# Kernel optimization log

Hardware: AMD Instinct MI355X
Metric: run time of the kernel (lower is better)

Reference implementation:

```python
"""Hybrid diffusion / flow-matching backbone: DEPTH layers of one trunk.

Each layer has two adaLN-modulated pre-RMSNorm sub-layers.
  1. A parallel-branch token mixer. One combined input projection feeds three branches:
     (A) bidirectional gated linear attention (GLA, chunked, low-rank data-dependent decay);
     (B) grouped-query softmax attention with per-head RMS-normalised q/k and 2-D axial rotary
         positions on latent tokens, swept in 128-query blocks;
     (C) centred width-4 depthwise conv followed by a bidirectional RG-LRU.
     Each branch is projected to D_MODEL, the branches are merged with per-channel sigmoid gates
     computed from the normalised input, and one output projection follows.
  2. A dense SwiGLU FFN.
The context sequence is an un-noised prefix that uses the same weights. It is modulated by
SiLU(c_ctx) instead of SiLU(c) and reads only context tokens. Latent tokens read all latent
and all context tokens: the context K/V are appended in the softmax, and the GLA / RG-LRU
latent scans start from the final context state of their own direction.

Inputs:  x (BATCH, SEQ, D_MODEL), c (BATCH, D_MODEL), ctx (BATCH, CTX_LEN, D_MODEL), c_ctx (D_MODEL,),
         per-layer weights stacked along a leading DEPTH axis.
Output:  latent stream (BATCH, SEQ, D_MODEL) after the final RMSNorm.
"""
import jax
import jax.numpy as jnp
from jax import lax
import numpy as np

D_MODEL = 2048
BATCH = 4
SEQ = 2048
DEPTH = 4

GRID_W = 64
CTX_LEN = 256
NORM_EPS = 1e-6
N_MOD = 6

GLA_HEADS = 4
GLA_DK = D_MODEL // 2
GLA_DV = D_MODEL
GLA_HDK = GLA_DK // GLA_HEADS
GLA_HDV = GLA_DV // GLA_HEADS
GLA_RANK = 16
GLA_GATE_NORM = 16.0
GLA_CHUNK = 64

ATT_HEADS = 16
ATT_KV_HEADS = 4
ATT_HD = 128
ATT_GROUP = ATT_HEADS // ATT_KV_HEADS
ATT_Q = ATT_HEADS * ATT_HD
ATT_KV = ATT_KV_HEADS * ATT_HD
Q_BLOCK = 128
ROPE_THETA = 10000.0
ROPE_AXIS_PAIRS = ATT_HD // 4

LRU_W = D_MODEL
LRU_BLOCKS = 16
LRU_BS = LRU_W // LRU_BLOCKS
LRU_C = 8.0
CONV_W = 4
CONV_LEFT = 2

N_BRANCH = 3
FFN_HIDDEN = -(-8 * D_MODEL // (3 * 256)) * 256

SPLITS = (GLA_DK, GLA_DK, GLA_DV, GLA_DV, 2 * GLA_RANK, ATT_Q, ATT_KV, ATT_KV, LRU_W, LRU_W, N_BRANCH * D_MODEL)
N_IN = sum(SPLITS)


def rmsnorm(x, g):
    xf = x.astype(jnp.float32)
    y = xf * lax.rsqrt(jnp.mean(xf * xf, axis=-1, keepdims=True) + NORM_EPS)
    return (y * g.astype(jnp.float32)).astype(x.dtype)


def modulate(x, shift, scale):
    return x * (1 + scale) + shift


def split_cols(p):
    return jnp.split(p, np.cumsum(SPLITS)[:-1].tolist(), axis=-1)


def flip(z):
    return jnp.flip(z, axis=1)


def axial_rope(n_tokens):
    '''cos/sin tables (T, ATT_HD/2): first half of the rotary pairs encode the row, second half the column.'''
    rows = n_tokens // GRID_W
    row = jnp.repeat(jnp.arange(rows, dtype=jnp.float32), GRID_W)
    col = jnp.tile(jnp.arange(GRID_W, dtype=jnp.float32), rows)
    inv = ROPE_THETA ** (-jnp.arange(ROPE_AXIS_PAIRS, dtype=jnp.float32) / ROPE_AXIS_PAIRS)
    ang = jnp.concatenate([row[:, None] * inv, col[:, None] * inv], axis=-1)
    return jnp.cos(ang), jnp.sin(ang)


def apply_rope(x, cos, sin):
    c_ = cos[None, :, None, :].astype(x.dtype)
    s_ = sin[None, :, None, :].astype(x.dtype)
    x1, x2 = x[..., 0::2], x[..., 1::2]
    return jnp.stack([x1 * c_ - x2 * s_, x1 * s_ + x2 * c_], axis=-1).reshape(x.shape)


def gla_scan(q, k, v, log_a, s0):
    '''One directional chunked GLA pass.
    q, k, log_a: (B, T, H, DK); v: (B, T, H, DV); s0: (B, H, DK, DV) float32.
    S_t = diag(a_t) S_{t-1} + k_t^T v_t ; o_t = q_t S_t.  Returns (o (B,T,H,DV), S_T).'''
    B, T, H, _ = q.shape
    n = T // GLA_CHUNK

    def chunks(z):
        return z.astype(jnp.float32).reshape(B, n, GLA_CHUNK, H, z.shape[-1]).transpose(1, 0, 3, 2, 4)

    qc, kc, vc, gc = chunks(q), chunks(k), chunks(v), chunks(log_a)
    b = jnp.cumsum(gc, axis=3)
    b_last = b[:, :, :, -1:, :]
    q_dec = qc * jnp.exp(b)
    k_dec = kc * jnp.exp(b_last - b)
    lower = jnp.tril(jnp.ones((GLA_CHUNK, GLA_CHUNK), dtype=bool))
    att = jnp.einsum('nbhid,nbhjd->nbhij', q_dec, kc * jnp.exp(-b))
    att = jnp.where(lower, att, 0.0)
    o_intra = jnp.einsum('nbhij,nbhjv->nbhiv', att, vc)

    def step(s, xs):
        qd, kd, vv, dl = xs
        o = jnp.einsum('bhid,bhdv->bhiv', qd, s)
        s = s * dl[:, :, 0, :, None] + jnp.einsum('bhjd,bhjv->bhdv', kd, vv)
        return s, o

    s_fin, o_inter = lax.scan(step, s0, (q_dec, k_dec, vc, jnp.exp(b_last)))
    o = (o_intra + o_inter).transpose(1, 0, 3, 2, 4).reshape(B, T, H, v.shape[-1])
    return o.astype(v.dtype), s_fin


def gla_prep(q, k, v, dec, w_decay, b_decay):
    B, T, _ = q.shape
    la = jax.nn.log_sigmoid(
        jnp.einsum('btnr,nrk->btnk', dec.reshape(B, T, 2, GLA_RANK).astype(jnp.float32), w_decay.astype(jnp.float32))
        + b_decay.astype(jnp.float32)) / GLA_GATE_NORM
    la = la.reshape(B, T, 2, GLA_HEADS, GLA_HDK)
    qh = q.reshape(B, T, GLA_HEADS, GLA_HDK) * (GLA_HDK ** -0.5)
    kh = k.reshape(B, T, GLA_HEADS, GLA_HDK)
    vh = v.reshape(B, T, GLA_HEADS, GLA_HDV)
    return qh, kh, vh, la[:, :, 0], la[:, :, 1]


def gla_out(o, r, norm_g):
    B, T = o.shape[:2]
    return rmsnorm(o, norm_g).reshape(B, T, GLA_DV).astype(r.dtype) * jax.nn.silu(r)


def gla_branch(q, k, v, r, dec, cq, ck, cv, cr, cdec, w_decay, b_decay, norm_g, need_ctx):
    qh, kh, vh, lf, lb = gla_prep(q, k, v, dec, w_decay, b_decay)
    cqh, ckh, cvh, clf, clb = gla_prep(cq, ck, cv, cdec, w_decay, b_decay)
    B = q.shape[0]
    s0 = jnp.zeros((B, GLA_HEADS, GLA_HDK, GLA_HDV), jnp.float32)
    oc_f, s_f = gla_scan(cqh, ckh, cvh, clf, s0)
    oc_b, s_b = gla_scan(flip(cqh), flip(ckh), flip(cvh), flip(clb), s0)
    o_f, _ = gla_scan(qh, kh, vh, lf, s_f)
    o_b, _ = gla_scan(flip(qh), flip(kh), flip(vh), flip(lb), s_b)
    out = gla_out(o_f + flip(o_b), r, norm_g)
    out_c = gla_out(oc_f + flip(oc_b), cr, norm_g) if need_ctx else None
    return out, out_c


def gqa_attend(q, k, v):
    s = jnp.einsum('bqkgd,bskd->bkgqs', q.astype(jnp.float32), k.astype(jnp.float32)) * (ATT_HD ** -0.5)
    p = jax.nn.softmax(s, axis=-1)
    return jnp.einsum('bkgqs,bskd->bqkgd', p.astype(v.dtype), v)


def gqa_branch(q, k, v, cq, ck, cv, q_g, k_g, cos, sin, need_ctx):
    B, T, _ = q.shape
    Lc = cq.shape[1]

    def heads(z, n):
        return z.reshape(z.shape[0], z.shape[1], n, ATT_HD)

    qh = apply_rope(rmsnorm(heads(q, ATT_HEADS), q_g), cos, sin)
    kh = apply_rope(rmsnorm(heads(k, ATT_KV_HEADS), k_g), cos, sin)
    vh = heads(v, ATT_KV_HEADS)
    cqh = rmsnorm(heads(cq, ATT_HEADS), q_g)
    ckh = rmsnorm(heads(ck, ATT_KV_HEADS), k_g)
    cvh = heads(cv, ATT_KV_HEADS)
    k_all = jnp.concatenate([kh, ckh], axis=1)
    v_all = jnp.concatenate([vh, cvh], axis=1)
    nb = T // Q_BLOCK
    qb = qh.reshape(B, nb, Q_BLOCK, ATT_KV_HEADS, ATT_GROUP, ATT_HD).transpose(1, 0, 2, 3, 4, 5)
    o = lax.map(lambda blk: gqa_attend(blk, k_all, v_all), qb)
    out = o.transpose(1, 0, 2, 3, 4, 5).reshape(B, T, ATT_Q)
    out_c = None
    if need_ctx:
        out_c = gqa_attend(cqh.reshape(B, Lc, ATT_KV_HEADS, ATT_GROUP, ATT_HD), ckh, cvh).reshape(B, Lc, ATT_Q)
    return out, out_c


def dwconv_centred(x, w, b):
    T = x.shape[1]
    xp = jnp.pad(x, ((0, 0), (CONV_LEFT, CONV_W - 1 - CONV_LEFT), (0, 0)))
    out = b
    for j in range(CONV_W):
        out = out + xp[:, j:j + T] * w[j]
    return out


def _lin_combine(left, right):
    a_l, b_l = left
    a_r, b_r = right
    return a_l * a_r, a_r * b_l + b_r


def rglru_scan(x, w_a, b_a, w_i, b_i, lam, h0, reset_first):
    '''h_t = a_t h_{t-1} + sqrt(1 - a_t^2) (i_t x_t), a_t = sigmoid(lam)^(8 r_t). x (B,T,W), h0 (B,W).'''
    B, T, W = x.shape
    xf = x.astype(jnp.float32)
    xb = xf.reshape(B, T, LRU_BLOCKS, LRU_BS)
    r = jax.nn.sigmoid(jnp.einsum('btnk,nkj->btnj', xb, w_a.astype(jnp.float32)).reshape(B, T, W) + b_a)
    i = jax.nn.sigmoid(jnp.einsum('btnk,nkj->btnj', xb, w_i.astype(jnp.float32)).reshape(B, T, W) + b_i)
    log_a = -LRU_C * r * jax.nn.softplus(-lam.astype(jnp.float32))
    a = jnp.exp(log_a)
    mult = jnp.sqrt(-jnp.expm1(2.0 * log_a))
    if reset_first:
        mult = mult.at[:, 0].set(1.0)
    a_cum, h = lax.associative_scan(_lin_combine, (a, mult * i * xf), axis=1)
    h = h + a_cum * h0[:, None]
    return h.astype(x.dtype), h[:, -1]


def lru_branch(x_lat, y_lat, x_ctx, y_ctx, conv_w, conv_b, w_a, b_a, w_i, b_i, lam, need_ctx):
    xl = dwconv_centred(x_lat, conv_w, conv_b)
    xc = dwconv_centred(x_ctx, conv_w, conv_b)
    h0 = jnp.zeros((x_lat.shape[0], LRU_W), jnp.float32)
    hc_f, s_f = rglru_scan(xc, w_a[0], b_a[0], w_i[0], b_i[0], lam[0], h0, True)
    hc_b, s_b = rglru_scan(flip(xc), w_a[1], b_a[1], w_i[1], b_i[1], lam[1], h0, True)
    hl_f, _ = rglru_scan(xl, w_a[0], b_a[0], w_i[0], b_i[0], lam[0], s_f, False)
    hl_b, _ = rglru_scan(flip(xl), w_a[1], b_a[1], w_i[1], b_i[1], lam[1], s_b, False)
    out = (hl_f + flip(hl_b)) * jax.nn.gelu(y_lat)
    out_c = (hc_f + flip(hc_b)) * jax.nn.gelu(y_ctx) if need_ctx else None
    return out, out_c


def merge_project(o_a, o_b, o_c, gate_logits, b_merge, w_branch, w_out):
    B, T, _ = o_a.shape
    gates = jax.nn.sigmoid(gate_logits.reshape(B, T, N_BRANCH, D_MODEL).astype(jnp.float32) + b_merge)
    proj = jnp.einsum('btnw,nwd->btnd', jnp.stack([o_a, o_b, o_c], axis=2), w_branch)
    merged = jnp.einsum('btnd,btnd->btd', gates.astype(proj.dtype), proj)
    return merged @ w_out


def hybrid_mixer(u, uc, w_in, gla_w_decay, gla_b_decay, gla_norm_g, q_norm_g, k_norm_g,
                 conv_w, conv_b, lru_w_a, lru_b_a, lru_w_i, lru_b_i, lru_lambda,
                 b_merge, w_branch, w_out, cos, sin, need_ctx):
    g_q, g_k, g_v, g_r, g_dec, a_q, a_k, a_v, l_x, l_y, gates = split_cols(u @ w_in)
    cg_q, cg_k, cg_v, cg_r, cg_dec, ca_q, ca_k, ca_v, cl_x, cl_y, cgates = split_cols(uc @ w_in)
    o_gla, oc_gla = gla_branch(g_q, g_k, g_v, g_r, g_dec, cg_q, cg_k, cg_v, cg_r, cg_dec,
                               gla_w_decay, gla_b_decay, gla_norm_g, need_ctx)
    o_att, oc_att = gqa_branch(a_q, a_k, a_v, ca_q, ca_k, ca_v, q_norm_g, k_norm_g, cos, sin, need_ctx)
    o_lru, oc_lru = lru_branch(l_x, l_y, cl_x, cl_y, conv_w, conv_b, lru_w_a, lru_b_a,
                               lru_w_i, lru_b_i, lru_lambda, need_ctx)
    y = merge_project(o_gla, o_att, o_lru, gates, b_merge, w_branch, w_out)
    yc = merge_project(oc_gla, oc_att, oc_lru, cgates, b_merge, w_branch, w_out) if need_ctx else None
    return y, yc


def swiglu(u, w_in, w_out):
    g, up = jnp.split(u @ w_in, 2, axis=-1)
    return (jax.nn.silu(g) * up) @ w_out


def setup_inputs(seed: int = 0) -> dict:
    key = jax.random.key(seed)
    ks = iter(jax.random.split(key, 32))
    f32 = jnp.float32
    D = D_MODEL

    def nrm(shape, scale):
        return jax.random.normal(next(ks), shape, f32) * scale

    u = jax.random.uniform(next(ks), (DEPTH, 2, LRU_W), f32, 0.9, 0.999)
    p = u ** (1.0 / LRU_C)
    return {
        'x': nrm((BATCH, SEQ, D), 1.0),
        'c': nrm((BATCH, D), 1.0),
        'ctx': nrm((BATCH, CTX_LEN, D), 1.0),
        'c_ctx': nrm((D,), 1.0),
        'w_mod': nrm((DEPTH, D, N_MOD * D), 0.5 * D ** -0.5),
        'b_mod': nrm((DEPTH, N_MOD * D), 0.02),
        'norm_mix_g': 1.0 + nrm((DEPTH, D), 0.02),
        'norm_ffn_g': 1.0 + nrm((DEPTH, D), 0.02),
        'w_in': nrm((DEPTH, D, N_IN), D ** -0.5),
        'gla_w_decay': nrm((DEPTH, 2, GLA_RANK, GLA_DK), GLA_RANK ** -0.5),
        'gla_b_decay': nrm((DEPTH, 2, GLA_DK), 0.5),
        'gla_norm_g': 1.0 + nrm((DEPTH, GLA_HDV), 0.02),
        'q_norm_g': 1.0 + nrm((DEPTH, ATT_HD), 0.02),
        'k_norm_g': 1.0 + nrm((DEPTH, ATT_HD), 0.02),
        'conv_w': nrm((DEPTH, CONV_W, LRU_W), CONV_W ** -0.5),
        'conv_b': nrm((DEPTH, LRU_W), 0.02),
        'lru_w_a': nrm((DEPTH, 2, LRU_BLOCKS, LRU_BS, LRU_BS), LRU_BS ** -0.5),
        'lru_b_a': nrm((DEPTH, 2, LRU_W), 0.02),
        'lru_w_i': nrm((DEPTH, 2, LRU_BLOCKS, LRU_BS, LRU_BS), LRU_BS ** -0.5),
        'lru_b_i': nrm((DEPTH, 2, LRU_W), 0.02),
        'lru_lambda': jnp.log(p) - jnp.log1p(-p),
        'b_merge': nrm((DEPTH, N_BRANCH, D), 0.02),
        'w_branch': nrm((DEPTH, N_BRANCH, GLA_DV, D), GLA_DV ** -0.5),
        'w_out': nrm((DEPTH, D, D), D ** -0.5),
        'w_ffn_in': nrm((DEPTH, D, 2 * FFN_HIDDEN), D ** -0.5),
        'w_ffn_out': nrm((DEPTH, FFN_HIDDEN, D), FFN_HIDDEN ** -0.5),
        'final_norm_g': 1.0 + nrm((D,), 0.02),
    }


def reference(x, c, ctx, c_ctx, w_mod, b_mod, norm_mix_g, norm_ffn_g, w_in, gla_w_decay, gla_b_decay,
              gla_norm_g, q_norm_g, k_norm_g, conv_w, conv_b, lru_w_a, lru_b_a, lru_w_i, lru_b_i,
              lru_lambda, b_merge, w_branch, w_out, w_ffn_in, w_ffn_out, final_norm_g):
    T = x.shape[1]
    cos, sin = axial_rope(T)
    sc = jax.nn.silu(c)
    scc = jax.nn.silu(c_ctx)
    h, hc = x, ctx
    for l in range(DEPTH):
        need_ctx = l < DEPTH - 1
        m = sc @ w_mod[l] + b_mod[l]
        mc = scc @ w_mod[l] + b_mod[l]
        sh1, s1, g1, sh2, s2, g2 = [z[:, None] for z in jnp.split(m, N_MOD, axis=-1)]
        csh1, cs1, cg1, csh2, cs2, cg2 = jnp.split(mc, N_MOD, axis=-1)
        u = modulate(rmsnorm(h, norm_mix_g[l]), sh1, s1)
        uc = modulate(rmsnorm(hc, norm_mix_g[l]), csh1, cs1)
        y, yc = hybrid_mixer(u, uc, w_in[l], gla_w_decay[l], gla_b_decay[l], gla_norm_g[l],
                             q_norm_g[l], k_norm_g[l], conv_w[l], conv_b[l], lru_w_a[l], lru_b_a[l],
                             lru_w_i[l], lru_b_i[l], lru_lambda[l], b_merge[l], w_branch[l], w_out[l],
                             cos, sin, need_ctx)
        h = h + g1 * y
        h = h + g2 * swiglu(modulate(rmsnorm(h, norm_ffn_g[l]), sh2, s2), w_ffn_in[l], w_ffn_out[l])
        if need_ctx:
            hc = hc + cg1 * yc
            hc = hc + cg2 * swiglu(modulate(rmsnorm(hc, norm_ffn_g[l]), csh2, cs2), w_ffn_in[l], w_ffn_out[l])
    return rmsnorm(h, final_norm_g)
```

## Files before the change

kernel.hip:

```cpp
#include <hip/hip_runtime.h>
#include <hip/hip_bf16.h>
#include <cstdio>
#include <cstdint>
#define LAS __attribute__((address_space(3)))
#define GAS __attribute__((address_space(1)))
namespace pg8 {
#define PG8_LAS __attribute__((address_space(3)))
typedef unsigned short bf16_t;
typedef short bf16x8 __attribute__((ext_vector_type(8)));
typedef float f32x4 __attribute__((ext_vector_type(4)));
typedef unsigned u32x4 __attribute__((ext_vector_type(4)));
constexpr int BM = 256, BK = 64, HALF = 128, HTB = HALF * BK * 2  , STAGE_BYTES = 8 * HTB, NXCD = 8, WGM = 8;

__host__ __device__ __forceinline__ int lds_byte(int r, int c) { const int st = (r >> 4) * 2 + (c >> 5), rr = r & 15, cc = c & 31, ob = rr * 64 + cc * 2; return st * 1024 + (ob ^ (((ob >> 9) & 1) << 5)); }
__host__ __device__ __forceinline__ void stage_rc(int b, int& R, int& C) { const int st = b / 1024, sb = b % 1024, swz = sb ^ (((sb >> 9) & 1) << 5); R = (st >> 1) * 16 + swz / 64; C = (st & 1) * 32 + (swz % 64) / 2; }
__host__ __device__ __forceinline__ int perm32(int rho) { const int n = rho >> 4, i = rho & 15; return 8 * (i >> 2) + 4 * n + (i & 3); }

struct Unit { int pm, pn; };
struct Gemm { const bf16_t* A; const bf16_t* Bt; int M, N, K; };

struct StaticOrder {
    int nM, nN, nwg, G, c;
    __host__ __device__ void init(int M, int N, int G_, int c_) { nM = M / BM; nN = N / BM; nwg = nM * nN; G = G_; c = c_; }
    __host__ __device__ bool next(int i, Unit& u) const {
        const long L = (long)i * G + c; if (L >= nwg) return false;
        int wgid = (int)L; { const int q = nwg / NXCD, r = nwg % NXCD, xcd = wgid % NXCD, off = wgid / NXCD; wgid = (xcd < r ? xcd * (q + 1) : r * (q + 1) + (xcd - r) * q) + off; }
        const int nig = WGM * nN, gid = wgid / nig, fm = gid * WGM, gsz = (nM - fm) < WGM ? (nM - fm) : WGM;
        u.pm = fm + ((wgid % nig) % gsz); u.pn = (wgid % nig) / gsz; return true;
    }
    __device__ __forceinline__ void a_ready(const Unit&) const {}
    __device__ __forceinline__ void done(const Unit&) const {}
};

__device__ __forceinline__ unsigned cvt_pk_bf16(float lo, float hi) { unsigned r; asm volatile("v_cvt_pk_bf16_f32 %0, %1, %2" : "=v"(r) : "v"(lo), "v"(hi)); return r; }
template <class Epi, class Sched, bool ALIGN_EPI = false, bool SP2 = false>
__device__ __forceinline__ void gemm_phase(PG8_LAS unsigned char* lds, const Gemm g, const Sched& S, const Epi& E) {
    int tid_ = threadIdx.x; asm volatile("" : "+v"(tid_));
    const int tid = tid_, wid = __builtin_amdgcn_readfirstlane(tid >> 6), lane = tid & 63, wr = wid >> 2, wc = wid & 3, fr = lane & 15, fq = lane >> 4;
    const int K = g.K, nt = K / BK;
    unsigned voffA[2], voffB[2];
#pragma unroll
    for (int i = 0; i < 2; ++i) { int R, C; stage_rc(tid * 16 + i * 8192, R, C); const int Rb = Epi::PERM ? ((R & ~31) + perm32(R & 31)) : R;
        voffA[i] = (unsigned)(R * K + C) * 2u; voffB[i] = (unsigned)(Rb * K + C) * 2u; }
    const size_t kstep = (size_t)(BK * 2);
    const size_t hstep = (size_t)HALF * K * 2;
    const size_t tstep = 2 * hstep;
    const unsigned ldsw = (unsigned)wid * 1024u;
    const int aoff = lds_byte(wr * 64 + fr, fq * 8), boff = lds_byte(wc * 32 + fr, fq * 8);
#define PG8_SA(b, h) (((b) * 2 + (h)) * HTB)
#define PG8_SB(b, h) ((4 + (b) * 2 + (h)) * HTB)
#define PG8_STAGE(bufoff, gbase, voff) do { _Pragma("unroll") for (int _i = 0; _i < 2; ++_i) \
        __builtin_amdgcn_global_load_lds((const unsigned*)((const char*)(gbase) + (voff)[_i]), (PG8_LAS unsigned*)(lds + (bufoff) + ldsw + _i * 8192), 16, 0, 0); } while (0)
#define PG8_LDA(dst, b, h) do { _Pragma("unroll") for (int m = 0; m < 4; ++m) _Pragma("unroll") for (int k = 0; k < 2; ++k) dst[m][k] = *(const PG8_LAS bf16x8*)(lds + PG8_SA(b, h) + aoff + m * 2048 + k * 1024); } while (0)
#define PG8_LDB(dst, b, h) do { _Pragma("unroll") for (int n = 0; n < 2; ++n) _Pragma("unroll") for (int k = 0; k < 2; ++k) dst[n][k] = *(const PG8_LAS bf16x8*)(lds + PG8_SB(b, h) + boff + n * 2048 + k * 1024); } while (0)
#define PG8_MMA(ai, bj, At, Bt) do { __builtin_amdgcn_s_setprio(1); _Pragma("unroll") for (int m = 0; m < 4; ++m) _Pragma("unroll") for (int n = 0; n < 2; ++n) _Pragma("unroll") for (int k = 0; k < 2; ++k) \
        acc[ai][bj][m][n] = __builtin_amdgcn_mfma_f32_16x16x32_bf16(Bt[n][k], At[m][k], acc[ai][bj][m][n], 0, 0, 0); __builtin_amdgcn_s_setprio(0); } while (0)
#define PG8_WAIT_V(n) asm volatile("s_waitcnt vmcnt(" #n ")" ::: "memory")
#define PG8_WAIT_L(n) asm volatile("s_waitcnt lgkmcnt(" #n ")" ::: "memory")
#define PG8_BAR __builtin_amdgcn_s_barrier()
#define PG8_SCHED __builtin_amdgcn_sched_barrier(0)
    Unit cur, nxt; int ui = 0;
    if (!S.next(0, cur)) return;
    f32x4 acc[2][2][4][2];
#pragma unroll
    for (int a = 0; a < 2; ++a)
#pragma unroll
        for (int b = 0; b < 2; ++b)
#pragma unroll
            for (int m = 0; m < 4; ++m)
#pragma unroll
                for (int n = 0; n < 2; ++n) acc[a][b][m][n] = (f32x4){0.f, 0.f, 0.f, 0.f};
    bf16x8 At[4][2], B0[2][2], B1[2][2];
    const char* cA = (const char*)g.A + (size_t)cur.pm * tstep; const char* cB = (const char*)g.Bt + (size_t)cur.pn * tstep;
    S.a_ready(cur);
    if constexpr (SP2) {
        PG8_STAGE(PG8_SB(0, 0), cB, voffB); PG8_STAGE(PG8_SB(0, 1), cB + hstep, voffB); PG8_STAGE(PG8_SA(0, 0), cA, voffA); PG8_STAGE(PG8_SA(0, 1), cA + hstep, voffA);
        if (wr == 1) PG8_BAR;
        PG8_WAIT_V(2); PG8_BAR;
        PG8_STAGE(PG8_SB(1, 0), cB + kstep, voffB); PG8_STAGE(PG8_SA(1, 0), cA + kstep, voffA); PG8_STAGE(PG8_SB(1, 1), cB + hstep + kstep, voffB);
        PG8_WAIT_V(6); PG8_BAR;
    } else {
        PG8_STAGE(PG8_SB(0, 0), cB, voffB); PG8_STAGE(PG8_SA(0, 0), cA, voffA); PG8_STAGE(PG8_SB(0, 1), cB + hstep, voffB); PG8_STAGE(PG8_SA(0, 1), cA + hstep, voffA);
        if (wr == 1) PG8_BAR;
        PG8_WAIT_V(4); PG8_BAR;
        PG8_STAGE(PG8_SB(1, 0), cB + kstep, voffB); PG8_STAGE(PG8_SA(1, 0), cA + kstep, voffA); PG8_STAGE(PG8_SB(1, 1), cB + hstep + kstep, voffB);
        PG8_WAIT_V(6); PG8_BAR;
    }
    for (;;) {
        const bool has_next = S.next(ui + 1, nxt);
        const char* nA = has_next ? (const char*)g.A + (size_t)nxt.pm * tstep : cA; const char* nB = has_next ? (const char*)g.Bt + (size_t)nxt.pn * tstep : cB;
        for (int t = 0; t < nt; t += 2) {
            const bool last = (t == nt - 2);
            const char* a1 = cA + (size_t)(t + 1) * kstep;
            const char* a2 = last ? nA : cA + (size_t)(t + 2) * kstep; const char* b2 = last ? nB : cB + (size_t)(t + 2) * kstep;
            const char* a3 = a2 + kstep; const char* b3 = b2 + kstep;
            if (last && has_next) S.a_ready(nxt);
            if constexpr (SP2) {
            PG8_LDB(B0, 0, 0); PG8_LDB(B1, 0, 1); PG8_SCHED; PG8_LDA(At, 0, 0); PG8_STAGE(PG8_SA(1, 1), a1 + hstep, voffA);
            PG8_WAIT_V(8); PG8_WAIT_L(0); PG8_BAR; PG8_MMA(0, 0, At, B0); PG8_MMA(0, 1, At, B1); PG8_BAR; PG8_SCHED;
            PG8_LDA(At, 0, 1); PG8_STAGE(PG8_SB(0, 0), b2, voffB); PG8_STAGE(PG8_SB(0, 1), b2 + hstep, voffB); PG8_STAGE(PG8_SA(0, 0), a2, voffA);
            PG8_WAIT_V(8); PG8_WAIT_L(0); PG8_BAR; PG8_MMA(1, 0, At, B0); PG8_MMA(1, 1, At, B1); PG8_BAR; PG8_SCHED;
            PG8_LDB(B0, 1, 0); PG8_LDB(B1, 1, 1); PG8_SCHED; PG8_LDA(At, 1, 0); PG8_STAGE(PG8_SA(0, 1), a2 + hstep, voffA);
            PG8_WAIT_V(8); PG8_WAIT_L(0); PG8_BAR; PG8_MMA(0, 0, At, B0); PG8_MMA(0, 1, At, B1); PG8_BAR; PG8_SCHED;
            PG8_LDA(At, 1, 1); PG8_STAGE(PG8_SB(1, 0), b3, voffB); PG8_STAGE(PG8_SB(1, 1), b3 + hstep, voffB); PG8_STAGE(PG8_SA(1, 0), a3, voffA);
            PG8_WAIT_V(8); PG8_WAIT_L(0); PG8_BAR; PG8_MMA(1, 0, At, B0); PG8_MMA(1, 1, At, B1); PG8_BAR; PG8_SCHED;
            } else {
            PG8_LDB(B0, 0, 0); PG8_SCHED; PG8_LDA(At, 0, 0); PG8_STAGE(PG8_SA(1, 1), a1 + hstep, voffA);
            PG8_WAIT_L(8); PG8_BAR; PG8_WAIT_L(0); PG8_MMA(0, 0, At, B0); PG8_BAR; PG8_SCHED;
            PG8_LDB(B1, 0, 1); PG8_STAGE(PG8_SB(0, 0), b2, voffB);
            PG8_BAR; PG8_WAIT_L(0); PG8_MMA(0, 1, At, B1); PG8_BAR;
            PG8_LDA(At, 0, 1); PG8_STAGE(PG8_SA(0, 0), a2, voffA);
            PG8_BAR; PG8_WAIT_L(0); PG8_MMA(1, 0, At, B0); PG8_BAR; PG8_SCHED;
            PG8_STAGE(PG8_SB(0, 1), b2 + hstep, voffB);
            PG8_WAIT_V(6); PG8_BAR; PG8_MMA(1, 1, At, B1); PG8_BAR;
            PG8_LDB(B0, 1, 0); PG8_SCHED; PG8_LDA(At, 1, 0); PG8_STAGE(PG8_SA(0, 1), a2 + hstep, voffA);
            PG8_WAIT_L(8); PG8_BAR; PG8_WAIT_L(0); PG8_MMA(0, 0, At, B0); PG8_BAR; PG8_SCHED;
            PG8_LDB(B1, 1, 1); PG8_STAGE(PG8_SB(1, 0), b3, voffB);
            PG8_BAR; PG8_WAIT_L(0); PG8_MMA(0, 1, At, B1); PG8_BAR;
            PG8_LDA(At, 1, 1); PG8_STAGE(PG8_SA(1, 0), a3, voffA);
            PG8_BAR; PG8_WAIT_L(0); PG8_MMA(1, 0, At, B0); PG8_BAR; PG8_SCHED;
            PG8_STAGE(PG8_SB(1, 1), b3 + hstep, voffB);
            PG8_WAIT_V(6); PG8_BAR; PG8_MMA(1, 1, At, B1); PG8_BAR;
            }
        }
        if constexpr (ALIGN_EPI) { if (wr == 0) PG8_BAR; }
        if constexpr (!Epi::AFTER_DRAIN) { E(acc, cur, wr, wc, fr, fq); S.done(cur); }
        if (!has_next) break;
        if (!E.keep(cur)) {
#pragma unroll
        for (int a = 0; a < 2; ++a)
#pragma unroll
            for (int b = 0; b < 2; ++b)
#pragma unroll
                for (int m = 0; m < 4; ++m)
#pragma unroll
                    for (int n = 0; n < 2; ++n) acc[a][b][m][n] = (f32x4){0.f, 0.f, 0.f, 0.f};
        }
        cur = nxt; cA = nA; cB = nB; ++ui;
        if constexpr (ALIGN_EPI) { if (wr == 1) PG8_BAR; }
    }
    PG8_WAIT_V(0);
    if constexpr (!ALIGN_EPI) { if (wr == 0) PG8_BAR; }
    PG8_BAR;
    if constexpr (Epi::AFTER_DRAIN) { E.fused(acc, cur, wr, wc, fr, fq, lds, wid, lane); S.done(cur); }
#undef PG8_SA
#undef PG8_SB
#undef PG8_STAGE
#undef PG8_LDA
#undef PG8_LDB
#undef PG8_MMA
#undef PG8_WAIT_V
#undef PG8_WAIT_L
#undef PG8_BAR
#undef PG8_SCHED
}
}
#define XB_TMO      128
#define XB_XCNT(j)  (256  + 64 * (j))
#define XB_XSUB(j)  (1280 + 64 * (j))
#define XB_XGEN(j)  (2304 + 64 * (j))
#define XB_TOP      3328
#define XB_TOPGEN   3392
#define XCD_BAR_WORDS 3456
#define XB_SPIN_CAP (1u << 18)

__device__ __forceinline__ unsigned xb_ld(unsigned* p)              { return __hip_atomic_load(p, __ATOMIC_RELAXED, __HIP_MEMORY_SCOPE_AGENT); }
__device__ __forceinline__ unsigned xb_add(unsigned* p, unsigned v) { return __hip_atomic_fetch_add(p, v, __ATOMIC_RELAXED, __HIP_MEMORY_SCOPE_AGENT); }
__device__ __forceinline__ unsigned xb_xcc_id() { return (unsigned)__builtin_amdgcn_s_getreg((3 << 11) | 20) & 0xFu; }
#define XB_SPIN(cond, bar) do { unsigned _sp = 0; while (cond) { __builtin_amdgcn_s_sleep(1); \
    if ((++_sp & 255u) == 0u) { if (xb_ld(&(bar)[XB_TMO])) break; if (_sp > XB_SPIN_CAP) { atomicAdd(&(bar)[XB_TMO], 1u); break; } } } } while (0)

struct XcdBarrier {
    unsigned* bar; unsigned x;
    volatile LAS unsigned* st;
};

__device__ __forceinline__ XcdBarrier xcd_barrier_post(unsigned* bar, volatile LAS unsigned* st) {
    XcdBarrier b; b.bar = bar; b.x = xb_xcc_id(); b.st = st;
    if (threadIdx.x == 0) (void)xb_add(&bar[XB_XCNT(b.x)], 1u);
    return b;
}
__device__ __forceinline__ void xcd_barrier_complete(unsigned* bar, unsigned x, unsigned& nloc, unsigned& nx) {
    const unsigned G = gridDim.x * gridDim.y * gridDim.z;
    unsigned sum, cnt, mine, sp = 0u;
    for (;;) {
        sum = 0u; cnt = 0u; mine = 0u;
#pragma unroll
        for (unsigned j = 0; j < 16; ++j) { const unsigned c = xb_ld(&bar[XB_XCNT(j)]); sum += c; cnt += (c > 0u) ? 1u : 0u; mine = (j == x) ? c : mine; }
        if (sum == G) break;
        __builtin_amdgcn_s_sleep(1);
        if ((++sp & 255u) == 0u) { if (xb_ld(&bar[XB_TMO])) break; if (sp > XB_SPIN_CAP) { atomicAdd(&bar[XB_TMO], 1u); break; } }
    }
    nloc = mine > 0u ? mine : 1u; nx = cnt > 0u ? cnt : 1u;
}

__device__ __forceinline__ void xcd_barrier(const XcdBarrier& b) {
    asm volatile("s_waitcnt vmcnt(0)" ::: "memory");
    __syncthreads();
    if (threadIdx.x == 0) {
        unsigned* bar = b.bar;
        __builtin_amdgcn_s_waitcnt(0);
        unsigned nloc = b.st[0], nx = b.st[1];
        if (nloc == 0u) { xcd_barrier_complete(bar, b.x, nloc, nx); b.st[0] = nloc; b.st[1] = nx; }
        const unsigned old = xb_add(&bar[XB_XSUB(b.x)], 1u);
        const unsigned gen = old / nloc;
        if (old + 1u == (gen + 1u) * nloc) {
            __builtin_amdgcn_fence(__ATOMIC_RELEASE, "agent");
            asm volatile("s_waitcnt vmcnt(0)" ::: "memory");
            const unsigned og = xb_add(&bar[XB_TOP], 1u);
            const unsigned tg = og / nx;
            if (og + 1u == (tg + 1u) * nx) xb_add(&bar[XB_TOPGEN], 1u);
            else XB_SPIN(xb_ld(&bar[XB_TOPGEN]) == tg, bar);
            __builtin_amdgcn_fence(__ATOMIC_ACQUIRE, "agent");
            xb_add(&bar[XB_XGEN(b.x)], 1u);
            asm volatile("s_waitcnt vmcnt(0)" ::: "memory");
        } else {
            XB_SPIN(xb_ld(&bar[XB_XGEN(b.x)]) == gen, bar);
            __builtin_amdgcn_fence(__ATOMIC_ACQUIRE, "agent");
            asm volatile("s_waitcnt vmcnt(0)" ::: "memory");
        }
    }
    __syncthreads();
}
#ifndef PH_MASK
#define PH_MASK 0xFFFFFFFFu
#endif
#define EN(k) (((PH_MASK) >> (k)) & 1u)
#ifndef REP_MASK
#define REP_MASK 0u
#endif
#define RP(k) (((REP_MASK) >> (k)) & 1u)
namespace mk {
typedef unsigned short bf16;
typedef short bf16x8 __attribute__((ext_vector_type(8)));
typedef short s16x4 __attribute__((ext_vector_type(4)));
typedef float f32x2 __attribute__((ext_vector_type(2)));
typedef float f32x4 __attribute__((ext_vector_type(4)));
typedef float f32x16 __attribute__((ext_vector_type(16)));
typedef unsigned u32x2 __attribute__((ext_vector_type(2)));
typedef unsigned u32x4 __attribute__((ext_vector_type(4)));

constexpr int D = 2048, NB = 4, TL = 2048, LC = 256, TT = 2304, M = NB * TT, DEPTH = 4;
constexpr int NIN = 19488, NP = 19456, NINP = 19712, FF = 5632, NF1 = 11264;
constexpr int C_GQ = 0, C_GK = 1024, C_GV = 2048, C_GR = 4096, C_AQ = 6144, C_AK = 8192, C_AV = 8704, C_LX = 9216, C_LY = 11264, C_GATE = 13312;
constexpr float EPS = 1e-6f;
constexpr int NWAVES = 8, NTHR = 512;

enum { I_X = 0, I_C, I_CTX, I_CCTX, I_WMOD, I_BMOD, I_NMIX, I_NFFN, I_WIN, I_GWD, I_GBD, I_GNG, I_QNG, I_KNG, I_CW, I_CB, I_LWA, I_LBA, I_LWI, I_LBI, I_LAM, I_BMERGE, I_WBR, I_WOUT,
       I_WF1, I_WF2, I_FNG, N_INPUTS };

constexpr size_t MiB = 1u << 20;
constexpr size_t WS_CTL = 0, CTL_ZERO_BYTES = 1 * MiB;
constexpr size_t WS_MOD = 1 * MiB, WS_ROPE = 2 * MiB, WS_DEC = 4 * MiB, WS_DL = 6 * MiB, WS_WL = 8 * MiB;
constexpr size_t WS_WIN = 16 * MiB, WIN_L = 77 * MiB;
constexpr size_t WS_WBR = 324 * MiB, WBR_L = 24 * MiB;
constexpr size_t WS_WOUT = 420 * MiB, WOUT_L = 8 * MiB;
constexpr size_t WS_WF1 = 452 * MiB, WF1_L = 44 * MiB;
constexpr size_t WS_WF2 = 628 * MiB, WF2_L = 22 * MiB;
constexpr size_t WS_H = 716 * MiB, WS_U = 788 * MiB, WS_PROJ = 824 * MiB;
constexpr size_t WS_QD = 1166 * MiB, QD_ONE = 18 * MiB;
constexpr size_t WS_OF = 1274 * MiB, WS_OB = 1310 * MiB;
constexpr size_t WS_LA = 1346 * MiB, ACT36 = 36 * MiB;
constexpr size_t WS_HS = 1490 * MiB;
constexpr size_t WS_OBR = 1562 * MiB;
constexpr size_t WS_MF = 1670 * MiB, WS_Y = WS_MF, WS_MG = 1742 * MiB, WS_ACT = 1778 * MiB, WS_END = 1877 * MiB;
static_assert((size_t)NINP * D * 2 == WIN_L && (size_t)M * NP * 2 == 342 * MiB && (size_t)M * D * 4 == 72 * MiB && (size_t)M * FF * 2 == 99 * MiB, "ws map");
constexpr int CW_BAR = 4096;

constexpr int LDS_MAIN = 155648, MISC_OFF = LDS_MAIN, LDS_BYTES = LDS_MAIN + 256;

__device__ __forceinline__ float bf2f(unsigned v) { return __uint_as_float(v << 16); }
__device__ __forceinline__ float bflo(unsigned v) { return __uint_as_float(v << 16); }
__device__ __forceinline__ float bfhi(unsigned v) { return __uint_as_float(v & 0xffff0000u); }
typedef __bf16 bf16x2_t __attribute__((ext_vector_type(2)));
__device__ __forceinline__ unsigned pk2(float lo, float hi) { f32x2 v = {lo, hi}; bf16x2_t b = __builtin_convertvector(v, bf16x2_t); return __builtin_bit_cast(unsigned, b); }
__device__ __forceinline__ bf16 f2bf(float f) { return (bf16)(pk2(f, 0.f) & 0xffffu); }
__device__ __forceinline__ float wave_sum(float v) {
#pragma unroll
    for (int o = 1; o < 64; o <<= 1) v += __shfl_xor(v, o);
    return v;
}
__device__ __forceinline__ float sigmoidf_(float x) { return 1.0f / (1.0f + __expf(-x)); }
__device__ __forceinline__ float siluf_(float x) { return x / (1.0f + __expf(-x)); }
__device__ __forceinline__ float gelu_tanh(float x) { const float u = 1.5957691216f * (x + 0.044715f * x * x * x); return x / (1.0f + __expf(-u)); }
__device__ __forceinline__ int crow(int r, int hi) { return (r & 3) + 8 * (r >> 2) + 4 * hi; }
#define MFMA32(a, b, c) __builtin_amdgcn_mfma_f32_32x32x16_bf16((a), (b), (c), 0, 0, 0)
#define MFMA16(a, b, c) __builtin_amdgcn_mfma_f32_16x16x32_bf16((a), (b), (c), 0, 0, 0)
typedef short v4i16_t __attribute__((ext_vector_type(4)));
__device__ __forceinline__ s16x4 vtr(LAS unsigned char* p) { return __builtin_bit_cast(s16x4, __builtin_amdgcn_ds_read_tr16_b64_v4i16((LAS v4i16_t*)p)); }
__device__ __forceinline__ bf16x8 cat8(s16x4 lo, s16x4 hi) { return __builtin_shufflevector(lo, hi, 0, 1, 2, 3, 4, 5, 6, 7); }

struct KArgs { const float* in[N_INPUTS]; float* out; unsigned char* ws; int ph_lo, ph_hi; };
struct Frame {
    LAS unsigned char* lds;
    int tid, lane, wave, vcu, G;
    const KArgs* ka;
    unsigned char* ws;
};
__device__ __forceinline__ void refresh(Frame& F) { int t = threadIdx.x; asm volatile("" : "+v"(t)); F.tid = t; F.lane = t & 63; F.wave = __builtin_amdgcn_readfirstlane(t >> 6); }
}

namespace pg8 {
__device__ __forceinline__ float ep_sigmoid(float x) { return 1.0f / (1.0f + __expf(-x)); }
struct EpiProj {
    static constexpr bool PERM = true, AFTER_DRAIN = false;
    bf16_t* P; float* DEC;
    __device__ __forceinline__ bool keep(const Unit&) const { return false; }
    __device__ __forceinline__ void operator()(const f32x4 (&acc)[2][2][4][2], const Unit& u, int wr, int wc, int fr, int fq) const {
        const int row0 = u.pm * BM + wr * 64 + fr;
        if (u.pn < 76) {
            const int col0 = u.pn * BM + wc * 32 + 8 * fq;
#pragma unroll
            for (int ai = 0; ai < 2; ++ai)
#pragma unroll
                for (int m = 0; m < 4; ++m) { bf16_t* rowp = P + (size_t)(row0 + ai * HALF + m * 16) * mk::NP + col0;
#pragma unroll
                    for (int bj = 0; bj < 2; ++bj) { const f32x4 v0 = acc[ai][bj][m][0], v1 = acc[ai][bj][m][1];
                        u32x4 w; w.x = cvt_pk_bf16(v0[0], v0[1]); w.y = cvt_pk_bf16(v0[2], v0[3]); w.z = cvt_pk_bf16(v1[0], v1[1]); w.w = cvt_pk_bf16(v1[2], v1[3]);
                        *(u32x4*)(rowp + bj * HALF) = w; } }
        } else if (wc == 0) {
#pragma unroll
            for (int ai = 0; ai < 2; ++ai)
#pragma unroll
                for (int m = 0; m < 4; ++m) { float* rp = DEC + (size_t)(row0 + ai * HALF + m * 16) * 32 + 8 * fq;
                    *(f32x4*)rp = acc[ai][0][m][0]; *(f32x4*)(rp + 4) = acc[ai][0][m][1]; }
        }
    }
};
struct EpiBranch {
    static constexpr bool PERM = true, AFTER_DRAIN = false;
    const bf16_t* P; const float* bmerge; bf16_t* MG;
    __device__ __forceinline__ bool keep(const Unit& u) const { return (u.pn >> 3) < 2; }
    static __device__ __forceinline__ void unpack8(const u32x4 g, const f32x4 b0, const f32x4 b1, float (&x)[8]) {
        x[0] = __uint_as_float(g.x << 16) + b0[0]; x[1] = __uint_as_float(g.x & 0xffff0000u) + b0[1]; x[2] = __uint_as_float(g.y << 16) + b0[2]; x[3] = __uint_as_float(g.y & 0xffff0000u) + b0[3];
        x[4] = __uint_as_float(g.z << 16) + b1[0]; x[5] = __uint_as_float(g.z & 0xffff0000u) + b1[1]; x[6] = __uint_as_float(g.w << 16) + b1[2]; x[7] = __uint_as_float(g.w & 0xffff0000u) + b1[3]; }
    __device__ __forceinline__ void operator()(f32x4 (&acc)[2][2][4][2], const Unit& u, int wr, int wc, int fr, int fq) const {
        const int n = u.pn >> 3, pn = u.pn & 7, pm = u.pm - 36 * n, n1 = n < 2 ? n + 1 : 2;
        const int col0 = pn * BM + wc * 32 + 8 * fq;
        const bf16_t* ga = P + (size_t)pm * BM * mk::NP + mk::C_GATE + n * 2048; const bf16_t* gb = P + (size_t)pm * BM * mk::NP + mk::C_GATE + n1 * 2048;
        const float* ba = bmerge + n * 2048; const float* bb = bmerge + n1 * 2048;
        const unsigned goff = (unsigned)((wr * 64 + fr) * mk::NP + col0);
#pragma unroll
        for (int ai = 0; ai < 2; ++ai)
#pragma unroll
            for (int m = 0; m < 4; ++m) { const unsigned go = goff + (unsigned)((ai * HALF + m * 16) * mk::NP);
#pragma unroll
                for (int bj = 0; bj < 2; ++bj) { float xa[8], xb[8];
                    unpack8(*(const u32x4*)(ga + go + bj * HALF), *(const f32x4*)(ba + col0 + bj * HALF), *(const f32x4*)(ba + col0 + bj * HALF + 4), xa);
                    unpack8(*(const u32x4*)(gb + go + bj * HALF), *(const f32x4*)(bb + col0 + bj * HALF), *(const f32x4*)(bb + col0 + bj * HALF + 4), xb);
#pragma unroll
                    for (int e = 0; e < 8; ++e) { const float num = n < 2 ? 1.0f + __expf(-xb[e]) : 1.0f; xa[e] = num * __builtin_amdgcn_rcpf(1.0f + __expf(-xa[e])); }
#pragma unroll
                    for (int e = 0; e < 4; ++e) { acc[ai][bj][m][0][e] *= xa[e]; acc[ai][bj][m][1][e] *= xa[4 + e]; } }
                if (m & 1) asm volatile("" ::: "memory"); }
        if (n == 2) { bf16_t* ob = MG + (size_t)pm * BM * 2048; const unsigned ooff = (unsigned)((wr * 64 + fr) * 2048 + col0);
#pragma unroll
            for (int ai = 0; ai < 2; ++ai)
#pragma unroll
                for (int m = 0; m < 4; ++m) { const unsigned oo = ooff + (unsigned)((ai * HALF + m * 16) * 2048);
#pragma unroll
                    for (int bj = 0; bj < 2; ++bj) { const f32x4 v0 = acc[ai][bj][m][0], v1 = acc[ai][bj][m][1];
                        u32x4 w; w.x = cvt_pk_bf16(v0[0], v0[1]); w.y = cvt_pk_bf16(v0[2], v0[3]); w.z = cvt_pk_bf16(v1[0], v1[1]); w.w = cvt_pk_bf16(v1[2], v1[3]);
                        *(u32x4*)(ob + oo + bj * HALF) = w; } } }
    }
};
struct EpiRes {
    static constexpr bool PERM = true, AFTER_DRAIN = false;
    bf16_t* Y; const float* gate;
    __device__ __forceinline__ bool keep(const Unit&) const { return false; }
    __device__ __forceinline__ void operator()(const f32x4 (&acc)[2][2][4][2], const Unit& u, int wr, int wc, int fr, int fq) const {
        const int b = u.pm / 9, rt = (u.pm - 9 * b) < 8 ? b : 4;
        const int row0 = u.pm * BM + wr * 64 + fr, col0 = u.pn * BM + wc * 32 + 8 * fq;
        f32x4 gv[2][2];
#pragma unroll
        for (int bj = 0; bj < 2; ++bj)
#pragma unroll
            for (int q = 0; q < 2; ++q) gv[bj][q] = *(const f32x4*)(gate + rt * 12288 + col0 + bj * HALF + 4 * q);
#pragma unroll
        for (int ai = 0; ai < 2; ++ai)
#pragma unroll
            for (int m = 0; m < 4; ++m) { bf16_t* yp = Y + (size_t)(row0 + ai * HALF + m * 16) * 2048 + col0;
#pragma unroll
                for (int bj = 0; bj < 2; ++bj) { const f32x4 v0 = acc[ai][bj][m][0] * gv[bj][0], v1 = acc[ai][bj][m][1] * gv[bj][1];
                    u32x4 w; w.x = cvt_pk_bf16(v0[0], v0[1]); w.y = cvt_pk_bf16(v0[2], v0[3]); w.z = cvt_pk_bf16(v1[0], v1[1]); w.w = cvt_pk_bf16(v1[2], v1[3]);
                    *(u32x4*)(yp + bj * HALF) = w; } }
    }
};
struct EpiSwiglu {
    static constexpr bool PERM = true, AFTER_DRAIN = false;
    bf16_t* ACT;
    __device__ __forceinline__ bool keep(const Unit&) const { return false; }
    __device__ __forceinline__ void operator()(const f32x4 (&acc)[2][2][4][2], const Unit& u, int wr, int wc, int fr, int fq) const {
        const int row0 = u.pm * BM + wr * 64 + fr, col0 = u.pn * HALF + wc * 32 + 8 * fq;
#pragma unroll
        for (int ai = 0; ai < 2; ++ai)
#pragma unroll
            for (int m = 0; m < 4; ++m) { float v[8];
#pragma unroll
                for (int n = 0; n < 2; ++n)
#pragma unroll
                    for (int e = 0; e < 4; ++e) { const float g = acc[ai][0][m][n][e], up = acc[ai][1][m][n][e]; v[4 * n + e] = g / (1.0f + __expf(-g)) * up; }
                u32x4 w; w.x = cvt_pk_bf16(v[0], v[1]); w.y = cvt_pk_bf16(v[2], v[3]); w.z = cvt_pk_bf16(v[4], v[5]); w.w = cvt_pk_bf16(v[6], v[7]);
                *(u32x4*)(ACT + (size_t)(row0 + ai * HALF + m * 16) * mk::FF + col0) = w; }
    }
};
struct BranchOrder {
    StaticOrder so;
    __device__ void init(int G, int c) { so.init(mk::M, 2048, G, c); }
    __device__ bool next(int i, Unit& u) const { const int it = i / 3, n = i - 3 * it; if (!so.next(it, u)) return false; u.pm += 36 * n; u.pn += 8 * n; return true; }
    __device__ __forceinline__ void a_ready(const Unit&) const {}
    __device__ __forceinline__ void done(const Unit&) const {}
};
}

namespace att {
using namespace mk;
constexpr int DH = 128, NW = 8, QBLK = 32, KVBLK = 64;
constexpr float SCALE = 0.088388347648318440f;
constexpr float THR = 8.f;
constexpr int LDQ = NP, LDK = NP, LDO = D;
constexpr int SHM_V = KVBLK * DH * 2, SHM_K = KVBLK * DH * 2, SHM_ATTN = 2 * SHM_V + 2 * SHM_K + NW * 64 * 4;
#define KSWZ(row, colB) ((row) * 256 + ((colB) ^ (((row) & 7) << 4)))
#define SBAR() __builtin_amdgcn_sched_barrier(0)
__device__ __forceinline__ unsigned cvtpk(float lo, float hi) { unsigned r; asm volatile("v_cvt_pk_bf16_f32 %0, %1, %2" : "=v"(r) : "v"(lo), "v"(hi)); return r; }
__device__ __forceinline__ void partialSM(f32x16& p0, f32x16& p1, float& m_reg, float& mn, float& alpha) {
  constexpr float C = SCALE * 1.4426950408889634f;
  float pmax = p0[0];
#pragma unroll
  for (int r = 1; r < 16; ++r) pmax = fmaxf(pmax, p0[r]);
#pragma unroll
  for (int r = 0; r < 16; ++r) pmax = fmaxf(pmax, p1[r]);
  { auto rr = __builtin_amdgcn_permlane32_swap(__float_as_uint(pmax), __float_as_uint(pmax), false, false);
    pmax = fmaxf(__uint_as_float(rr[0]), __uint_as_float(rr[1])); }
  if (__builtin_expect(__all(pmax - m_reg <= THR / SCALE), 1)) { mn = m_reg; alpha = 1.f; }
  else { mn = fmaxf(m_reg, pmax); alpha = __builtin_amdgcn_exp2f((m_reg - mn) * C); m_reg = mn; }
  float mnC = -mn * C;
#pragma unroll
  for (int r = 0; r < 16; ++r) p0[r] = fmaf(p0[r], C, mnC);
#pragma unroll
  for (int r = 0; r < 16; ++r) p1[r] = fmaf(p1[r], C, mnC);
#pragma unroll
  for (int r = 0; r < 16; ++r) p0[r] = __builtin_amdgcn_exp2f(p0[r]);
}
__device__ __forceinline__ void finishSM(f32x16& p0, f32x16& p1, float alpha, float& l_reg, bf16x8& pa0, bf16x8& pa1, bf16x8& pa2, bf16x8& pa3) {
#pragma unroll
  for (int r = 0; r < 16; ++r) p1[r] = __builtin_amdgcn_exp2f(p1[r]);
  float ps = 0;
#pragma unroll
  for (int r = 0; r < 16; ++r) ps += p0[r];
#pragma unroll
  for (int r = 0; r < 16; ++r) ps += p1[r];
  { auto rr = __builtin_amdgcn_permlane32_swap(__float_as_uint(ps), __float_as_uint(ps), false, false);
    ps = __uint_as_float(rr[0]) + __uint_as_float(rr[1]); }
  l_reg = l_reg * alpha + ps;
#define PK4(P, BASE, OUT) do { unsigned a0 = cvtpk(P[BASE + 0], P[BASE + 1]), a1 = cvtpk(P[BASE + 2], P[BASE + 3]);   \
    unsigned b0 = cvtpk(P[BASE + 4], P[BASE + 5]), b1 = cvtpk(P[BASE + 6], P[BASE + 7]);                              \
    auto r0 = __builtin_amdgcn_permlane32_swap(a0, b0, false, false); auto r1 = __builtin_amdgcn_permlane32_swap(a1, b1, false, false); \
    u32x4 w = {r0[0], r1[0], r0[1], r1[1]}; OUT = *reinterpret_cast<bf16x8*>(&w); } while (0)
  PK4(p0, 0, pa0); PK4(p0, 8, pa1); PK4(p1, 0, pa2); PK4(p1, 8, pa3);
#undef PK4
}
__device__ __forceinline__ void qkt(f32x16& p0, f32x16& p1, const bf16* Ks, const bf16x8* qr, int r32, int hi) {
  p0 = f32x16{}; p1 = f32x16{};
#pragma unroll
  for (int d0 = 0; d0 < 8; ++d0) { int cb = (d0 * 16 + hi * 8) * 2;
    bf16x8 b0 = *reinterpret_cast<const bf16x8*>((const char*)Ks + KSWZ(r32, cb));
    bf16x8 b1 = *reinterpret_cast<const bf16x8*>((const char*)Ks + KSWZ(32 + r32, cb));
    p0 = MFMA32(b0, qr[d0], p0);
    p1 = MFMA32(b1, qr[d0], p1); }
}
__device__ __forceinline__ int v_st(int k, int c) { const int kk = (k & ~0xC) | ((k & 4) << 1) | ((k & 8) >> 1); return ((kk >> 3) * 4 + (c >> 5)) * 512 + ((kk & 7) * 32 + (c & 31)) * 2; }
__device__ __forceinline__ int v_rd_base(int lane) { return ((lane & 3) << 3) | (((lane >> 2) & 3) << 6) | (((lane >> 4) & 1) << 5) | (((lane >> 5) & 1) << 8); }
constexpr int v_rd_off(int d0, int ks, int half) { return d0 * 512 + ks * 4096 + half * 2048; }
template <int OFF> __device__ __forceinline__ s16x4 tr_read(int vb) {
  s16x4 r; asm volatile("ds_read_b64_tr_b16 %0, %1 offset:%2" : "=&v"(r) : "v"(vb), "i"(OFF) : "memory"); return r;
}
template <int D0> __device__ __forceinline__ void pv_one(f32x16& od, int vb, bf16x8 pa0, bf16x8 pa1, bf16x8 pa2, bf16x8 pa3) {
  const s16x4 l0 = tr_read<v_rd_off(D0, 0, 0)>(vb), h0 = tr_read<v_rd_off(D0, 0, 1)>(vb), l1 = tr_read<v_rd_off(D0, 1, 0)>(vb), h1 = tr_read<v_rd_off(D0, 1, 1)>(vb);
  const s16x4 l2 = tr_read<v_rd_off(D0, 2, 0)>(vb), h2 = tr_read<v_rd_off(D0, 2, 1)>(vb), l3 = tr_read<v_rd_off(D0, 3, 0)>(vb), h3 = tr_read<v_rd_off(D0, 3, 1)>(vb);
  asm volatile("s_waitcnt lgkmcnt(0)" ::: "memory"); SBAR();
#define PK(L, H) (bf16x8){L[0], L[1], L[2], L[3], H[0], H[1], H[2], H[3]}
  od = MFMA32(pa0, PK(l0, h0), od);
  od = MFMA32(pa1, PK(l1, h1), od);
  od = MFMA32(pa2, PK(l2, h2), od);
  od = MFMA32(pa3, PK(l3, h3), od);
#undef PK
}
__device__ __forceinline__ void pv_d0(f32x16* o, int vb, bf16x8 pa0, bf16x8 pa1, bf16x8 pa2, bf16x8 pa3) {
  pv_one<0>(o[0], vb, pa0, pa1, pa2, pa3); pv_one<1>(o[1], vb, pa0, pa1, pa2, pa3); pv_one<2>(o[2], vb, pa0, pa1, pa2, pa3); pv_one<3>(o[3], vb, pa0, pa1, pa2, pa3);
}
__device__ __forceinline__ void attn_dense_body(const bf16* __restrict__ Qb, const bf16* __restrict__ Kh, const bf16* __restrict__ Vh, bf16* __restrict__ Ob, int seq, char* lds) {
  int tid_ = threadIdx.x; asm volatile("" : "+v"(tid_));
  const int tid = tid_, wid = tid >> 6, lane = tid & 63, r32 = lane & 31, hi = lane >> 5;
  bf16* V_lds = (bf16*)lds; bf16* K_lds = (bf16*)(lds + 2 * SHM_V);
  float* ws = (float*)(lds + 2 * SHM_V + 2 * SHM_K) + wid * 64; float* li_l = ws; float* al_l = ws + 32;
  float m_reg = -1e30f, l_reg = 0; f32x16 o[4] = {}; bf16x8 qr[8];
  const bf16* Qw = Qb + (long)(wid * QBLK + r32) * LDQ + hi * 8;
#pragma unroll
  for (int d0 = 0; d0 < 8; ++d0) qr[d0] = *reinterpret_cast<const bf16x8*>(Qw + d0 * 16);
  const int sr = tid >> 4, sc = (tid & 15) * 8, vst0 = v_st(sr, sc), vst1 = v_st(32 + sr, sc);
  const int vb0 = (int)(uintptr_t)V_lds + v_rd_base(lane);
  struct { bf16x8 vs0, vs1, ks0, ks1; } sr_[2];
  const unsigned go0 = (unsigned)(sr * LDK + sc), go1 = (unsigned)((32 + sr) * LDK + sc);
#define SLOAD(i, k0) do { const bf16* vb_ = Vh + (long)(k0) * LDK; const bf16* kb_ = Kh + (long)(k0) * LDK; \
    sr_[i].vs0 = *reinterpret_cast<const bf16x8*>(vb_ + go0); sr_[i].vs1 = *reinterpret_cast<const bf16x8*>(vb_ + go1); \
    sr_[i].ks0 = *reinterpret_cast<const bf16x8*>(kb_ + go0); sr_[i].ks1 = *reinterpret_cast<const bf16x8*>(kb_ + go1); } while (0)
#define SWRITE(b, i) do { *(bf16x8*)((char*)V_lds + (b) * SHM_V + vst0) = sr_[i].vs0;          \
    *(bf16x8*)((char*)V_lds + (b) * SHM_V + vst1) = sr_[i].vs1; int kc = sc * 2;               \
    *(bf16x8*)((char*)K_lds + (b) * SHM_K + KSWZ(sr, kc)) = sr_[i].ks0;                       \
    *(bf16x8*)((char*)K_lds + (b) * SHM_K + KSWZ(32 + sr, kc)) = sr_[i].ks1; } while (0)
#define SWAIT() asm volatile("s_waitcnt vmcnt(4)" ::: "memory")
#define RESC(a) do { if (__any((a) < 1.f)) { if (hi == 0) al_l[r32] = (a); asm volatile("s_waitcnt lgkmcnt(0)" ::: "memory"); \
    _Pragma("unroll") for (int d = 0; d < 4; ++d) _Pragma("unroll") for (int r = 0; r < 16; ++r) o[d][r] *= al_l[crow(r, hi)]; } } while (0)
  f32x16 pA0, pA1, pB0, pB1; float mnA, mnB, alA, alB; bf16x8 pa0, pa1, pa2, pa3; const int NT = seq / KVBLK;
  constexpr int SE = 0, SO = 1;
  SLOAD(SE, 0); asm volatile("s_waitcnt vmcnt(0)" ::: "memory"); SWRITE(0, SE); __syncthreads();
  qkt(pA0, pA1, K_lds, qr, r32, hi); partialSM(pA0, pA1, m_reg, mnA, alA);
  SLOAD(SO, KVBLK); if (2 < NT) SLOAD(SE, 2 * KVBLK);
  SWAIT(); SWRITE(1, SO); __syncthreads();
  for (int j = 1; j + 1 < NT; j += 2) {
    SBAR(); qkt(pB0, pB1, (bf16*)((char*)K_lds + SHM_K), qr, r32, hi);
    finishSM(pA0, pA1, alA, l_reg, pa0, pa1, pa2, pa3); SBAR();
    SLOAD(SO, (j + 2) * KVBLK); SBAR();
    pv_d0(o, vb0, pa0, pa1, pa2, pa3); partialSM(pB0, pB1, m_reg, mnB, alB);
    __syncthreads(); SWAIT(); SWRITE(0, SE);
    RESC(alB); __syncthreads();
    SBAR(); qkt(pA0, pA1, K_lds, qr, r32, hi);
    finishSM(pB0, pB1, alB, l_reg, pa0, pa1, pa2, pa3); SBAR();
    if (j + 3 < NT) SLOAD(SE, (j + 3) * KVBLK); SBAR();
    pv_d0(o, vb0 + (int)SHM_V, pa0, pa1, pa2, pa3); partialSM(pA0, pA1, m_reg, mnA, alA);
    __syncthreads(); SWAIT(); SWRITE(1, SO);
    RESC(alA); __syncthreads();
  }
  SBAR(); qkt(pB0, pB1, (bf16*)((char*)K_lds + SHM_K), qr, r32, hi);
  finishSM(pA0, pA1, alA, l_reg, pa0, pa1, pa2, pa3); SBAR();
  pv_d0(o, vb0, pa0, pa1, pa2, pa3); partialSM(pB0, pB1, m_reg, mnB, alB);
  __syncthreads(); RESC(alB);
  finishSM(pB0, pB1, alB, l_reg, pa0, pa1, pa2, pa3); SBAR();
  pv_d0(o, vb0 + (int)SHM_V, pa0, pa1, pa2, pa3);
  if (hi == 0) li_l[r32] = l_reg; asm volatile("s_waitcnt lgkmcnt(0)" ::: "memory");
  float rli[16];
#pragma unroll
  for (int r = 0; r < 16; ++r) rli[r] = __builtin_amdgcn_rcpf(li_l[crow(r, hi)]);
  bf16* Ow = Ob + (long)(wid * QBLK) * LDO; const unsigned oo = (unsigned)(4 * hi * LDO + r32);
#pragma unroll
  for (int r = 0; r < 16; ++r) { const unsigned off = oo + (unsigned)(((r & 3) + 8 * (r >> 2)) * LDO);
#pragma unroll
    for (int d0 = 0; d0 < 4; ++d0) Ow[off + d0 * 32] = f2bf(o[d0][r] * rli[r]); }
#undef SLOAD
#undef SWRITE
#undef SWAIT
#undef RESC
}
}

namespace mk {
#define LDS_WAIT() asm volatile("s_waitcnt lgkmcnt(0)" ::: "memory")

__device__ __forceinline__ void transpose_item(const float* W, size_t ldw, bf16* WT, size_t Kd, int k0, int nsrc0, int ndst0, LAS float* scr, int lane) {
#pragma unroll 8
    for (int i = 0; i < 32; ++i) { const int kk = 2 * i + (lane >> 5); scr[kk * 33 + (lane & 31)] = W[(size_t)(k0 + kk) * ldw + nsrc0 + (lane & 31)]; }
    LDS_WAIT(); asm volatile("" ::: "memory");
    const int c = lane & 7;
#pragma unroll
    for (int j = 0; j < 4; ++j) { const int n = (lane >> 3) + 8 * j; const LAS float* s = scr + (8 * c) * 33 + n;
        u32x4 o; o.x = pk2(s[0 * 33], s[1 * 33]); o.y = pk2(s[2 * 33], s[3 * 33]); o.z = pk2(s[4 * 33], s[5 * 33]); o.w = pk2(s[6 * 33], s[7 * 33]);
        *(u32x4*)(WT + (size_t)(ndst0 + n) * Kd + k0 + 8 * c) = o; }
    LDS_WAIT(); asm volatile("" ::: "memory");
}
constexpr int IT_WIN = 32 * 609, IT_WBR = 3 * 32 * 64, IT_WOUT = 32 * 64, IT_WF1 = 32 * 352, IT_WF2 = 88 * 64, IT_LRU = 512;
constexpr int IT_LAYER = IT_WIN + IT_WBR + IT_WOUT + IT_WF1 + IT_WF2 + IT_LRU;

__device__ __forceinline__ void phase_prologue(Frame& F) {
    refresh(F);
    const int gw = F.vcu * NWAVES + F.wave, NGW = F.G * NWAVES, lane = F.lane;
    LAS float* scr = (LAS float*)(F.lds + F.wave * 16384);
    unsigned char* ws = F.ws;
    for (int it = gw; it < DEPTH * IT_LAYER; it += NGW) {
        const int l = it / IT_LAYER; int r = it - l * IT_LAYER;
        if (r < IT_WIN) { const int kb = r / 609, nb = r - kb * 609, ns = 32 * nb; const int nd = ns < 6144 ? ns : (ns < 6176 ? 19456 + (ns - 6144) : ns - 32);
            transpose_item(F.ka->in[I_WIN] + (size_t)l * D * NIN, NIN, (bf16*)(ws + WS_WIN + l * WIN_L), D, 64 * kb, ns, nd, scr, lane); continue; }
        r -= IT_WIN;
        if (r < IT_WBR) { const int n = r / 2048, rr = r - n * 2048, kb = rr >> 6, nb = rr & 63;
            transpose_item(F.ka->in[I_WBR] + ((size_t)l * 3 + n) * D * D, D, (bf16*)(ws + WS_WBR + l * WBR_L), D, 64 * kb, 32 * nb, n * 2048 + 32 * nb, scr, lane); continue; }
        r -= IT_WBR;
        if (r < IT_WOUT) { const int kb = r >> 6, nb = r & 63;
            transpose_item(F.ka->in[I_WOUT] + (size_t)l * D * D, D, (bf16*)(ws + WS_WOUT + l * WOUT_L), D, 64 * kb, 32 * nb, 32 * nb, scr, lane); continue; }
        r -= IT_WOUT;
        if (r < IT_WF1) { const int kb = r / 352, nb = r - kb * 352, ns = 32 * nb; const int up = ns >= FF ? 1 : 0, j = ns - up * FF; const int nd = (j >> 7) * 256 + up * 128 + (j & 127);
            transpose_item(F.ka->in[I_WF1] + (size_t)l * D * NF1, NF1, (bf16*)(ws + WS_WF1 + l * WF1_L), D, 64 * kb, ns, nd, scr, lane); continue; }
        r -= IT_WF1;
        if (r < IT_WF2) { const int kb = r >> 6, nb = r & 63;
            transpose_item(F.ka->in[I_WF2] + (size_t)l * FF * D, D, (bf16*)(ws + WS_WF2 + l * WF2_L), FF, 64 * kb, 32 * nb, 32 * nb, scr, lane); continue; }
        r -= IT_WF2;
        {
            const int sub = r & 7, mat = r >> 3, gate = mat & 1, n = (mat >> 1) & 15, dir = mat >> 5, kb = sub >> 2, nb = sub & 3;
            const float* W = (gate ? F.ka->in[I_LWI] : F.ka->in[I_LWA]) + (((size_t)l * 2 + dir) * 16 + n) * 128 * 128;
            transpose_item(W, 128, ((bf16*)(F.ws + WS_WL)) + ((size_t)l * 16 + n) * 512 * 128, 128, 64 * kb, 32 * nb, (dir * 2 + gate) * 128 + 32 * nb, scr, lane); }
    }
    for (int i = gw * 64 + lane; i < DEPTH * 224 * 256; i += NGW * 64) { const int l = i / (224 * 256), r = i - l * 224 * 256;
        *(u32x4*)((bf16*)(ws + WS_WIN + l * WIN_L) + (size_t)NIN * D + (size_t)r * 8) = (u32x4){0u, 0u, 0u, 0u}; }
    for (int row = gw; row < M; row += NGW) { const int b = row / TT, t = row - b * TT;
        const f32x4* src = (const f32x4*)(t < TL ? F.ka->in[I_X] + ((size_t)b * TL + t) * D : F.ka->in[I_CTX] + ((size_t)b * LC + (t - TL)) * D);
        f32x4* dst = (f32x4*)(((float*)(F.ws + WS_H)) + (size_t)row * D);
#pragma unroll
        for (int j = 0; j < 8; ++j) dst[lane + 64 * j] = src[lane + 64 * j]; }
    for (int i = gw * 64 + lane; i < TL * 64; i += NGW * 64) { const int t = i >> 6, p = i & 63; const int rr = t >> 6, cc = t & 63;
        const float inv = exp2f(-(float)(p & 31) * (13.287712379549449f / 32.0f)); const float ang = (float)(p < 32 ? rr : cc) * inv;
        ((float*)(F.ws + WS_ROPE))[i] = cosf(ang); ((float*)(F.ws + WS_ROPE))[TL * 64 + i] = sinf(ang); }
    __syncthreads();
    LAS float* SC = (LAS float*)F.lds; LAS float* RED = (LAS float*)(F.lds + 40960);
    for (int i = F.tid; i < 5 * D; i += NTHR) { const int rt = i / D, k = i - rt * D; const float c = rt < 4 ? F.ka->in[I_C][rt * D + k] : F.ka->in[I_CCTX][k]; SC[i] = siluf_(c); }
    __syncthreads();
    for (int u = F.vcu; u < DEPTH * 192; u += F.G) { const int l = u / 192, cb = u - l * 192; const int cg = F.tid & 15, ks = F.tid >> 4;
        const float* wp = F.ka->in[I_WMOD] + ((size_t)l * D + ks * 64) * (6 * D) + cb * 64 + cg * 4;
        f32x4 a0 = {0, 0, 0, 0}, a1 = a0, a2 = a0, a3 = a0, a4 = a0;
#pragma unroll 8
        for (int k = 0; k < 64; ++k) { const f32x4 w = *(const f32x4*)(wp + (size_t)k * (6 * D)); const int kk = ks * 64 + k;
            a0 += SC[kk] * w; a1 += SC[D + kk] * w; a2 += SC[2 * D + kk] * w; a3 += SC[3 * D + kk] * w; a4 += SC[4 * D + kk] * w; }
        *(LAS f32x4*)(RED + (ks * 5 + 0) * 64 + cg * 4) = a0; *(LAS f32x4*)(RED + (ks * 5 + 1) * 64 + cg * 4) = a1; *(LAS f32x4*)(RED + (ks * 5 + 2) * 64 + cg * 4) = a2;
        *(LAS f32x4*)(RED + (ks * 5 + 3) * 64 + cg * 4) = a3; *(LAS f32x4*)(RED + (ks * 5 + 4) * 64 + cg * 4) = a4;
        __syncthreads();
        if (F.tid < 320) { const int rt = F.tid >> 6, c = F.tid & 63; float s = F.ka->in[I_BMOD][(size_t)l * 6 * D + cb * 64 + c];
#pragma unroll 8
            for (int k2 = 0; k2 < 32; ++k2) s += RED[(k2 * 5 + rt) * 64 + c];
            ((float*)(F.ws + WS_MOD))[((size_t)l * 5 + rt) * (6 * D) + cb * 64 + c] = s; }
        __syncthreads();
    }
}

__device__ __forceinline__ void phase_norm(Frame& F, int l, const float* gain, int i_shift, int i_scale, bool has_y) {
    refresh(F);
    const int gw = F.vcu * NWAVES + F.wave, NGW = F.G * NWAVES, lane = F.lane;
    for (int row = gw; row < M; row += NGW) { const int b = row / TT, t = row - b * TT, rt = t < TL ? b : 4;
        f32x4* hp = (f32x4*)(((float*)(F.ws + WS_H)) + (size_t)row * D); f32x4 v[8]; float ss = 0.f;
#pragma unroll
        for (int j = 0; j < 8; ++j) v[j] = hp[lane + 64 * j];
        if (has_y) { const u32x2* yp = (const u32x2*)(((bf16*)(F.ws + WS_Y)) + (size_t)row * D);
#pragma unroll
            for (int j = 0; j < 8; ++j) { const u32x2 y = yp[lane + 64 * j]; v[j].x += bflo(y.x); v[j].y += bfhi(y.x); v[j].z += bflo(y.y); v[j].w += bfhi(y.y); hp[lane + 64 * j] = v[j]; } }
#pragma unroll
        for (int j = 0; j < 8; ++j) ss += (v[j].x * v[j].x + v[j].y * v[j].y) + (v[j].z * v[j].z + v[j].w * v[j].w);
        const float rstd = 1.0f / sqrtf(wave_sum(ss) * (1.0f / D) + EPS);
        const float* mod = ((float*)(F.ws + WS_MOD)) + ((size_t)l * 5 + rt) * (6 * D);
        u32x2* up = (u32x2*)(((bf16*)(F.ws + WS_U)) + (size_t)row * D);
#pragma unroll
        for (int j = 0; j < 8; ++j) { const int c4 = lane + 64 * j; const f32x4 g = ((const f32x4*)gain)[c4], sc = ((const f32x4*)(mod + i_scale * D))[c4], sh = ((const f32x4*)(mod + i_shift * D))[c4];
            const f32x4 o = (v[j] * rstd * g) * (sc + 1.0f) + sh; u32x2 w; w.x = pk2(o.x, o.y); w.y = pk2(o.z, o.w); up[c4] = w; } }
}
__device__ __forceinline__ void phase_final(Frame& F) {
    refresh(F);
    const int gw = F.vcu * NWAVES + F.wave, NGW = F.G * NWAVES, lane = F.lane; const float* gain = F.ka->in[I_FNG];
    for (int idx = gw; idx < NB * TL; idx += NGW) { const int b = idx / TL, t = idx - b * TL; const size_t row = (size_t)b * TT + t;
        const f32x4* hp = (const f32x4*)(((float*)(F.ws + WS_H)) + row * D); const u32x2* yp = (const u32x2*)(((bf16*)(F.ws + WS_Y)) + row * D); f32x4 v[8]; float ss = 0.f;
#pragma unroll
        for (int j = 0; j < 8; ++j) { v[j] = hp[lane + 64 * j]; const u32x2 y = yp[lane + 64 * j]; v[j].x += bflo(y.x); v[j].y += bfhi(y.x); v[j].z += bflo(y.y); v[j].w += bfhi(y.y);
            ss += (v[j].x * v[j].x + v[j].y * v[j].y) + (v[j].z * v[j].z + v[j].w * v[j].w); }
        const float rstd = 1.0f / sqrtf(wave_sum(ss) * (1.0f / D) + EPS);
        f32x4* op = (f32x4*)(F.ka->out + (size_t)idx * D);
#pragma unroll
        for (int j = 0; j < 8; ++j) { const int c4 = lane + 64 * j; op[c4] = v[j] * rstd * ((const f32x4*)gain)[c4]; } }
}

__device__ __forceinline__ void prep_attn(Frame& F, int l) {
    refresh(F);
    const int gw = F.vcu * NWAVES + F.wave, NGW = F.G * NWAVES, lane = F.lane;
    const float gq0 = F.ka->in[I_QNG][l * 128 + 2 * lane], gq1 = F.ka->in[I_QNG][l * 128 + 2 * lane + 1], gk0 = F.ka->in[I_KNG][l * 128 + 2 * lane], gk1 = F.ka->in[I_KNG][l * 128 + 2 * lane + 1];
    for (int row = gw; row < M; row += NGW) { const int t = row % TT; const bool lat = t < TL;
        unsigned* base = (unsigned*)(((bf16*)(F.ws + WS_PROJ)) + (size_t)row * NP + C_AQ) + lane;
        float cs = 1.f, sn = 0.f; if (lat) { cs = ((float*)(F.ws + WS_ROPE))[t * 64 + lane]; sn = ((float*)(F.ws + WS_ROPE))[TL * 64 + t * 64 + lane]; }
        unsigned x[20];
#pragma unroll
        for (int h = 0; h < 20; ++h) x[h] = base[h * 64];
#pragma unroll
        for (int h = 0; h < 20; ++h) { const float x1 = bflo(x[h]), x2 = bfhi(x[h]); const float ss = wave_sum(x1 * x1 + x2 * x2);
            const float rstd = 1.0f / sqrtf(ss * (1.0f / 128.0f) + EPS); const float y1 = x1 * rstd * (h < 16 ? gq0 : gk0), y2 = x2 * rstd * (h < 16 ? gq1 : gk1);
            base[h * 64] = pk2(y1 * cs - y2 * sn, y1 * sn + y2 * cs); } }
}
__device__ __forceinline__ void prep_gla(Frame& F, int l) {
    refresh(F);
    LAS float* DECs = (LAS float*)F.lds;
    const int tid = F.tid, dir = F.wave >> 2, cp = tid & 255;
    for (int u = F.vcu; u < 288; u += F.G) { const int b = u / 72, rem = u - b * 72, c = rem >> 1, half = rem & 1; const size_t R0 = (size_t)b * TT + 64 * c;
        __syncthreads();
        *(LAS f32x4*)(DECs + tid * 4) = *(const f32x4*)(((float*)(F.ws + WS_DEC)) + R0 * 32 + tid * 4);
        __syncthreads();
        const int k0 = half * 512 + 2 * cp;
        f32x2 wv[16];
#pragma unroll
        for (int r = 0; r < 16; ++r) wv[r] = *(const f32x2*)(F.ka->in[I_GWD] + (((size_t)l * 2 + dir) * 16 + r) * 1024 + k0);
        const f32x2 bd = *(const f32x2*)(F.ka->in[I_GBD] + ((size_t)l * 2 + dir) * 1024 + k0);
        const bf16* pq = ((bf16*)(F.ws + WS_PROJ)) + R0 * NP + C_GQ; const bf16* pk = ((bf16*)(F.ws + WS_PROJ)) + R0 * NP + C_GK;
        bf16* QDp = ((bf16*)(F.ws + WS_QD)) + ((size_t)dir * M + R0) * 1024; bf16* KNp = ((bf16*)(F.ws + WS_QD)) + ((size_t)(2 + dir) * M + R0) * 1024;
        f32x2 run = {0.f, 0.f};
#pragma unroll 8
        for (int i = 0; i < 64; ++i) { const int t = dir ? 63 - i : i; f32x2 z = bd;
#pragma unroll
            for (int r4 = 0; r4 < 4; ++r4) { const f32x4 dv = *(const LAS f32x4*)(DECs + t * 32 + dir * 16 + 4 * r4);
                z += dv.x * wv[4 * r4] + dv.y * wv[4 * r4 + 1] + dv.z * wv[4 * r4 + 2] + dv.w * wv[4 * r4 + 3]; }
            run.x += (fminf(z.x, 0.f) - __logf(1.0f + __expf(-fabsf(z.x)))) * 0.0625f; run.y += (fminf(z.y, 0.f) - __logf(1.0f + __expf(-fabsf(z.y)))) * 0.0625f;
            const unsigned q2 = *(const unsigned*)(pq + (unsigned)(t * NP + k0)), k2 = *(const unsigned*)(pk + (unsigned)(t * NP + k0));
            const float e0 = __expf(run.x), e1 = __expf(run.y), n0 = __expf(-run.x), n1 = __expf(-run.y);
            *(unsigned*)(QDp + (unsigned)(t * 1024 + k0)) = pk2(bflo(q2) * 0.0625f * e0, bfhi(q2) * 0.0625f * e1);
            *(unsigned*)(KNp + (unsigned)(t * 1024 + k0)) = pk2(bflo(k2) * n0, bfhi(k2) * n1); }
        { f32x2 dl; dl.x = __expf(run.x); dl.y = __expf(run.y); *(f32x2*)(((float*)(F.ws + WS_DL)) + ((size_t)dir * 144 + b * 36 + c) * 1024 + k0) = dl; }
    }
}
__device__ __forceinline__ void prep_lru(Frame& F, int l) {
    refresh(F);
    constexpr int XBS = 272, XFS = 528, O_XF = 64 * XBS;
    LAS unsigned char* lds = F.lds;
    const int tid = F.tid, lane = F.lane, wv = F.wave, i16 = lane & 15, g4 = lane >> 4;
    const int n = F.vcu & 15, slot = F.vcu >> 4, nslot = F.G >> 4;
    bf16x8 Bf[4][4];
#pragma unroll
    for (int gi = 0; gi < 4; ++gi)
#pragma unroll
        for (int ks = 0; ks < 4; ++ks) Bf[gi][ks] = *(const bf16x8*)(((bf16*)(F.ws + WS_WL)) + (((size_t)l * 16 + n) * 512 + gi * 128 + 16 * wv + i16) * 128 + 32 * ks + 8 * g4);
    const int C = 128 * n + 16 * wv + i16;
    float ba[2], bi[2], sp8[2];
#pragma unroll
    for (int d = 0; d < 2; ++d) { ba[d] = F.ka->in[I_LBA][((size_t)l * 2 + d) * D + C]; bi[d] = F.ka->in[I_LBI][((size_t)l * 2 + d) * D + C];
        const float lam = F.ka->in[I_LAM][((size_t)l * 2 + d) * D + C]; sp8[d] = 8.0f * (fmaxf(-lam, 0.f) + __logf(1.0f + __expf(-fabsf(lam)))); }
    const int cgp = tid & 15, tk = tid >> 4; const int cch = 128 * n + 8 * cgp;
    for (int tt = slot; tt < M / 64; tt += nslot) { const int R0 = 64 * tt, b = R0 / TT, tq = R0 - b * TT;
        const int seq_lo = tq < TL ? b * TT : b * TT + TL, seq_hi = tq < TL ? b * TT + TL : (b + 1) * TT;
        f32x4 cw[4][2], cbv[2];
#pragma unroll
        for (int j = 0; j < 4; ++j) { cw[j][0] = *(const f32x4*)(F.ka->in[I_CW] + ((size_t)l * 4 + j) * D + cch); cw[j][1] = *(const f32x4*)(F.ka->in[I_CW] + ((size_t)l * 4 + j) * D + cch + 4); }
        cbv[0] = *(const f32x4*)(F.ka->in[I_CB] + (size_t)l * D + cch); cbv[1] = *(const f32x4*)(F.ka->in[I_CB] + (size_t)l * D + cch + 4);
#pragma unroll
        for (int q = 0; q < 2; ++q) { const int tok = tk + 32 * q, row = R0 + tok; f32x4 a0 = cbv[0], a1 = cbv[1];
#pragma unroll
            for (int j = 0; j < 4; ++j) { const int rr = row + j - 2; u32x4 xv = {0u, 0u, 0u, 0u};
                if (rr >= seq_lo && rr < seq_hi) xv = *(const u32x4*)(((bf16*)(F.ws + WS_PROJ)) + (size_t)rr * NP + C_LX + cch);
                f32x4 x0 = {bflo(xv.x), bfhi(xv.x), bflo(xv.y), bfhi(xv.y)}, x1 = {bflo(xv.z), bfhi(xv.z), bflo(xv.w), bfhi(xv.w)};
                a0 += cw[j][0] * x0; a1 += cw[j][1] * x1; }
            *(LAS f32x4*)(lds + O_XF + tok * XFS + cgp * 32) = a0; *(LAS f32x4*)(lds + O_XF + tok * XFS + cgp * 32 + 16) = a1;
            u32x4 w; w.x = pk2(a0.x, a0.y); w.y = pk2(a0.z, a0.w); w.z = pk2(a1.x, a1.y); w.w = pk2(a1.z, a1.w);
            *(LAS u32x4*)(lds + tok * XBS + cgp * 16) = w; }
        __syncthreads();
        f32x4 acc[4][4];
#pragma unroll
        for (int tb = 0; tb < 4; ++tb)
#pragma unroll
            for (int gi = 0; gi < 4; ++gi) acc[tb][gi] = (f32x4){0.f, 0.f, 0.f, 0.f};
#pragma unroll
        for (int tb = 0; tb < 4; ++tb)
#pragma unroll
            for (int ks = 0; ks < 4; ++ks) { const bf16x8 a = *(const LAS bf16x8*)(lds + (16 * tb + i16) * XBS + (32 * ks + 8 * g4) * 2);
#pragma unroll
                for (int gi = 0; gi < 4; ++gi) acc[tb][gi] = MFMA16(a, Bf[gi][ks], acc[tb][gi]); }
        const int first0 = b * TT + TL, first1 = b * TT + TL + LC - 1;
#pragma unroll
        for (int tb = 0; tb < 4; ++tb)
#pragma unroll
            for (int rg = 0; rg < 4; ++rg) { const int tok = 16 * tb + 4 * g4 + rg, row = R0 + tok; const float x = *(const LAS float*)(lds + O_XF + tok * XFS + (16 * wv + i16) * 4);
#pragma unroll
                for (int d = 0; d < 2; ++d) { const float r = sigmoidf_(acc[tb][2 * d][rg] + ba[d]), ig = sigmoidf_(acc[tb][2 * d + 1][rg] + bi[d]);
                    const float la = -r * sp8[d], a = __expf(la); float mult = sqrtf(fmaxf(1.0f - a * a, 0.f)); if (row == (d ? first1 : first0)) mult = 1.0f;
                    ((bf16*)(F.ws + WS_LA))[((size_t)d * M + row) * D + C] = f2bf(la); ((bf16*)(F.ws + WS_LA))[((size_t)(2 + d) * M + row) * D + C] = f2bf(mult * ig * x); } }
        __syncthreads();
    }
}

__device__ __forceinline__ void gla_unit(Frame& F, int unit) {
    refresh(F);
    constexpr int QS = 528, KS = 576, AS = 144;
    constexpr int O_QD = 0, O_KN = 33792, O_KD = 67584, O_V = 104448, O_ATT = 141312, O_DL = 150528;
    LAS unsigned char* lds = F.lds;
    const int wv = F.wave;
    const int b = unit >> 4, hd = (unit >> 2) & 3, dir = (unit >> 1) & 1, half = unit & 1;
    const bf16* gQD = ((bf16*)(F.ws + WS_QD)) + (size_t)dir * M * 1024 + hd * 256; const bf16* gKN = ((bf16*)(F.ws + WS_QD)) + (size_t)(2 + dir) * M * 1024 + hd * 256;
    const bf16* gV = ((bf16*)(F.ws + WS_PROJ)) + C_GV + hd * 512 + half * 256;
    bf16* gO = (dir ? ((bf16*)(F.ws + WS_OB)) : ((bf16*)(F.ws + WS_OF))) + hd * 512 + half * 256 + 32 * wv;
    const float* gDL = ((float*)(F.ws + WS_DL)) + ((size_t)dir * 144 + b * 36) * 1024 + hd * 256;
    f32x16 S[8];
#pragma unroll
    for (int i = 0; i < 8; ++i) S[i] = f32x16{};
    u32x4 pq[4], pn[4], pv[4]; f32x4 pdl;
#define GLA_CHUNK(s_) (dir ? 35 - (s_) : ((s_) < 4 ? 32 + (s_) : (s_) - 4))
#define GLA_PREFETCH(s_) do { const int c_ = GLA_CHUNK(s_); const size_t R_ = (size_t)b * TT + 64 * c_; \
        _Pragma("unroll") for (int i = 0; i < 4; ++i) { pq[i] = *(const u32x4*)(gQD + (R_ + 16 * i) * 1024 + vq); pn[i] = *(const u32x4*)(gKN + (R_ + 16 * i) * 1024 + vq); } } while (0)
    { const int tid = F.tid; const unsigned vq = (unsigned)((tid >> 5) * 1024 + 8 * (tid & 31)); GLA_PREFETCH(0); }
    for (int s = 0; s < 36; ++s) {
        int t_ = F.tid; asm volatile("" : "+v"(t_));
        const int tid = t_, lane = tid & 63, r32 = lane & 31, hh = lane >> 5, i16 = lane & 15, g4 = lane >> 4;
        const unsigned vq = (unsigned)((tid >> 5) * 1024 + 8 * (tid & 31)), vv = (unsigned)((tid >> 5) * NP + 8 * (tid & 31));
        LAS unsigned char* lq = lds + (tid >> 5) * QS + 16 * (tid & 31); LAS unsigned char* lk = lds + (tid >> 5) * KS + 16 * (tid & 31);
        const int c = GLA_CHUNK(s); const size_t R0 = (size_t)b * TT + 64 * c;
#pragma unroll
        for (int i = 0; i < 4; ++i) { *(LAS u32x4*)(lq + O_QD + i * 16 * QS) = pq[i]; *(LAS u32x4*)(lq + O_KN + i * 16 * QS) = pn[i]; *(LAS u32x4*)(lk + O_KD + i * 16 * KS) = pn[i]; }
#pragma unroll
        for (int i = 0; i < 4; ++i) pv[i] = *(const u32x4*)(gV + (R0 + 16 * i) * NP + vv);
        pdl = *(const f32x4*)(gDL + (size_t)c * 1024 + (tid & 63) * 4);
        __syncthreads();
        { const int ib = wv >> 1, jb0 = 2 * (wv & 1); f32x4 at0 = {0.f, 0.f, 0.f, 0.f}, at1 = at0;
#pragma unroll
            for (int ks = 0; ks < 8; ++ks) { const int cb = (32 * ks + 8 * g4) * 2;
                const bf16x8 a = *(const LAS bf16x8*)(lds + O_QD + (16 * ib + i16) * QS + cb);
                const bf16x8 b0 = *(const LAS bf16x8*)(lds + O_KN + (16 * jb0 + i16) * QS + cb), b1 = *(const LAS bf16x8*)(lds + O_KN + (16 * (jb0 + 1) + i16) * QS + cb);
                at0 = MFMA16(a, b0, at0); at1 = MFMA16(a, b1, at1); }
#pragma unroll
            for (int rg = 0; rg < 4; ++rg) { const int i = 16 * ib + 4 * g4 + rg, j0 = 16 * jb0 + i16, j1 = j0 + 16;
                const bool k0 = dir ? (j0 >= i) : (j0 <= i), k1 = dir ? (j1 >= i) : (j1 <= i);
                *(LAS bf16*)(lds + O_ATT + i * AS + j0 * 2) = k0 ? f2bf(at0[rg]) : (bf16)0; *(LAS bf16*)(lds + O_ATT + i * AS + j1 * 2) = k1 ? f2bf(at1[rg]) : (bf16)0; } }
        f32x16 o0 = f32x16{}, o1 = f32x16{};
#pragma unroll
        for (int dkb = 0; dkb < 8; ++dkb)
#pragma unroll
            for (int st = 0; st < 2; ++st) { u32x4 pb; pb.x = pk2(S[dkb][8 * st + 0], S[dkb][8 * st + 1]); pb.y = pk2(S[dkb][8 * st + 2], S[dkb][8 * st + 3]);
                pb.z = pk2(S[dkb][8 * st + 4], S[dkb][8 * st + 5]); pb.w = pk2(S[dkb][8 * st + 6], S[dkb][8 * st + 7]); const bf16x8 bfr = __builtin_bit_cast(bf16x8, pb);
                const int dko = (32 * dkb + 16 * st + 4 * hh) * 2;
                const s16x4 l0 = *(const LAS s16x4*)(lds + O_QD + r32 * QS + dko), h0 = *(const LAS s16x4*)(lds + O_QD + r32 * QS + dko + 16);
                const s16x4 l1 = *(const LAS s16x4*)(lds + O_QD + (32 + r32) * QS + dko), h1 = *(const LAS s16x4*)(lds + O_QD + (32 + r32) * QS + dko + 16);
                o0 = MFMA32(cat8(l0, h0), bfr, o0); o1 = MFMA32(cat8(l1, h1), bfr, o1); }
#pragma unroll
        for (int i = 0; i < 4; ++i) *(LAS u32x4*)(lk + O_V + i * 16 * KS) = pv[i];
        if (tid < 64) *(LAS f32x4*)(lds + O_DL + tid * 16) = pdl;
        __syncthreads();
        bf16x8 Vf[4];
#pragma unroll
        for (int ks = 0; ks < 4; ++ks) { LAS unsigned char* p = lds + O_V + (16 * ks + 8 * hh + (i16 >> 2)) * KS + (32 * wv + 16 * (g4 & 1) + 4 * (i16 & 3)) * 2;
            Vf[ks] = cat8(vtr(p), vtr(p + 4 * KS)); }
#pragma unroll
        for (int ks = 0; ks < 4; ++ks) { const int cb = (16 * ks + 8 * hh) * 2;
            const bf16x8 a0 = *(const LAS bf16x8*)(lds + O_ATT + r32 * AS + cb), a1 = *(const LAS bf16x8*)(lds + O_ATT + (32 + r32) * AS + cb);
            o0 = MFMA32(a0, Vf[ks], o0); o1 = MFMA32(a1, Vf[ks], o1); }
        { bf16* ob = gO + R0 * D; const unsigned lo_ = (unsigned)(4 * hh * D + r32);
#pragma unroll
          for (int rg = 0; rg < 16; ++rg) { const unsigned off = lo_ + (unsigned)(((rg & 3) + 8 * (rg >> 2)) * D);
            ob[off] = f2bf(o0[rg]); ob[off + 32 * D] = f2bf(o1[rg]); } }
        if (s + 1 < 36) GLA_PREFETCH(s + 1);
#pragma unroll
        for (int dkb = 0; dkb < 8; ++dkb) {
#pragma unroll
            for (int ks = 0; ks < 4; ++ks) { LAS unsigned char* p = lds + O_KD + (16 * ks + 8 * hh + (i16 >> 2)) * KS + (32 * dkb + 16 * (g4 & 1) + 4 * (i16 & 3)) * 2;
                S[dkb] = MFMA32(cat8(vtr(p), vtr(p + 4 * KS)), Vf[ks], S[dkb]); }
#pragma unroll
            for (int q = 0; q < 4; ++q) { const f32x4 dl = *(const LAS f32x4*)(lds + O_DL + (32 * dkb + 8 * q + 4 * hh) * 4);
                S[dkb][4 * q + 0] *= dl.x; S[dkb][4 * q + 1] *= dl.y; S[dkb][4 * q + 2] *= dl.z; S[dkb][4 * q + 3] *= dl.w; } }
        __syncthreads();
    }
#undef GLA_CHUNK
#undef GLA_PREFETCH
}
__device__ __forceinline__ void lru_scan_unit(Frame& F, int unit) {
    refresh(F);
    LAS float* SEG = (LAS float*)F.lds;
    const int b = unit >> 5, d = (unit >> 4) & 1, g = unit & 15, cg = F.lane & 15, seg = F.wave * 4 + (F.lane >> 4), ch = 128 * g + 8 * cg;
    const bf16* la = ((bf16*)(F.ws + WS_LA)) + (size_t)d * M * D + ch; const bf16* bx = ((bf16*)(F.ws + WS_LA)) + (size_t)(2 + d) * M * D + ch; bf16* hs = ((bf16*)(F.ws + WS_HS)) + (size_t)d * M * D + ch;
    const int p0 = 72 * seg;
#define LRU_ROW(p) ((size_t)b * TT + (d == 0 ? ((p) < LC ? TL + (p) : (p) - LC) : ((p) < LC ? TL + LC - 1 - (p) : TL - 1 - ((p) - LC))))
    float h[8], A[8];
#pragma unroll
    for (int e = 0; e < 8; ++e) { h[e] = 0.f; A[e] = 1.f; }
#pragma unroll 8
    for (int i = 0; i < 72; ++i) { const size_t row = LRU_ROW(p0 + i); const u32x4 lv = *(const u32x4*)(la + row * D), bv = *(const u32x4*)(bx + row * D);
        const unsigned lw[4] = {lv.x, lv.y, lv.z, lv.w}, bw[4] = {bv.x, bv.y, bv.z, bv.w};
#pragma unroll
        for (int e = 0; e < 4; ++e) { const float a0 = __expf(bflo(lw[e])), a1 = __expf(bfhi(lw[e]));
            h[2 * e] = a0 * h[2 * e] + bflo(bw[e]); h[2 * e + 1] = a1 * h[2 * e + 1] + bfhi(bw[e]); A[2 * e] *= a0; A[2 * e + 1] *= a1; } }
    __syncthreads();
    { LAS float* sp = SEG + (seg * 16 + cg) * 16;
      *(LAS f32x4*)(sp) = (f32x4){A[0], A[1], A[2], A[3]}; *(LAS f32x4*)(sp + 4) = (f32x4){A[4], A[5], A[6], A[7]};
      *(LAS f32x4*)(sp + 8) = (f32x4){h[0], h[1], h[2], h[3]}; *(LAS f32x4*)(sp + 12) = (f32x4){h[4], h[5], h[6], h[7]}; }
    __syncthreads();
#pragma unroll
    for (int e = 0; e < 8; ++e) h[e] = 0.f;
    for (int s2 = 0; s2 < seg; ++s2) { const LAS float* sp = SEG + (s2 * 16 + cg) * 16;
        const f32x4 a0 = *(const LAS f32x4*)(sp), a1 = *(const LAS f32x4*)(sp + 4), h0 = *(const LAS f32x4*)(sp + 8), h1 = *(const LAS f32x4*)(sp + 12);
        h[0] = a0.x * h[0] + h0.x; h[1] = a0.y * h[1] + h0.y; h[2] = a0.z * h[2] + h0.z; h[3] = a0.w * h[3] + h0.w;
        h[4] = a1.x * h[4] + h1.x; h[5] = a1.y * h[5] + h1.y; h[6] = a1.z * h[6] + h1.z; h[7] = a1.w * h[7] + h1.w; }
#pragma unroll 8
    for (int i = 0; i < 72; ++i) { const size_t row = LRU_ROW(p0 + i); const u32x4 lv = *(const u32x4*)(la + row * D), bv = *(const u32x4*)(bx + row * D);
        const unsigned lw[4] = {lv.x, lv.y, lv.z, lv.w}, bw[4] = {bv.x, bv.y, bv.z, bv.w}; unsigned ow[4];
#pragma unroll
        for (int e = 0; e < 4; ++e) { const float a0 = __expf(bflo(lw[e])), a1 = __expf(bfhi(lw[e]));
            h[2 * e] = a0 * h[2 * e] + bflo(bw[e]); h[2 * e + 1] = a1 * h[2 * e + 1] + bfhi(bw[e]); ow[e] = pk2(h[2 * e], h[2 * e + 1]); }
        *(u32x4*)(hs + row * D) = (u32x4){ow[0], ow[1], ow[2], ow[3]}; }
#undef LRU_ROW
    __syncthreads();
}
__device__ __forceinline__ void attn_unit_latent(Frame& F, int idx) {
    const int qb = idx & 7, g = (idx >> 3) & 3, kvh = (idx >> 5) & 3, b = idx >> 7, h = kvh * 4 + g;
    const size_t r0 = (size_t)b * TT + 256 * qb, k0 = (size_t)b * TT;
    att::attn_dense_body(((bf16*)(F.ws + WS_PROJ)) + r0 * NP + C_AQ + h * 128, ((bf16*)(F.ws + WS_PROJ)) + k0 * NP + C_AK + kvh * 128, ((bf16*)(F.ws + WS_PROJ)) + k0 * NP + C_AV + kvh * 128, ((bf16*)(F.ws + WS_OBR)) + (size_t)M * D + r0 * D + h * 128, TT, (char*)F.lds);
    __syncthreads();
}
__device__ __forceinline__ void attn_unit_ctx(Frame& F, int idx) {
    const int h = idx & 15, b = idx >> 4, kvh = h >> 2; const size_t r0 = (size_t)b * TT + TL;
    att::attn_dense_body(((bf16*)(F.ws + WS_PROJ)) + r0 * NP + C_AQ + h * 128, ((bf16*)(F.ws + WS_PROJ)) + r0 * NP + C_AK + kvh * 128, ((bf16*)(F.ws + WS_PROJ)) + r0 * NP + C_AV + kvh * 128, ((bf16*)(F.ws + WS_OBR)) + (size_t)M * D + r0 * D + h * 128, LC, (char*)F.lds);
    __syncthreads();
}
__device__ __forceinline__ void phase_mix(Frame& F) {
    const int w = F.vcu;
    if (w < 64) { if constexpr (EN(6)) gla_unit(F, w); if constexpr (RP(7)) gla_unit(F, w); return; }
    const int w2 = w - 64, NA = F.G - 64;
    if constexpr (EN(7)) for (int idx = w2; idx < 512; idx += NA) attn_unit_latent(F, idx);
    if constexpr (RP(8)) for (int idx = w2; idx < 512; idx += NA) attn_unit_latent(F, idx);
    { const int nshort = 3 * NA - 512, j = w2 - (NA - nshort);
      if (nshort > 0 && j >= 0) { for (int it = j; it < 128; it += nshort) lru_scan_unit(F, it); for (int it = j; it < 64; it += nshort) attn_unit_ctx(F, it); }
      else if (nshort <= 0) { for (int it = w2; it < 128; it += NA) lru_scan_unit(F, it); for (int it = w2; it < 64; it += NA) attn_unit_ctx(F, it); } }
}

__device__ __forceinline__ void phase_post(Frame& F, int l) {
    refresh(F);
    const int gw = F.vcu * NWAVES + F.wave, NGW = F.G * NWAVES, lane = F.lane;
    f32x4 gn0 = *(const f32x4*)(F.ka->in[I_GNG] + l * 512 + 8 * lane), gn1 = *(const f32x4*)(F.ka->in[I_GNG] + l * 512 + 8 * lane + 4);
    for (int row = gw; row < M; row += NGW) {
#pragma unroll
        for (int hd = 0; hd < 4; ++hd) { const int col = hd * 512 + 8 * lane;
            const u32x4 a = *(const u32x4*)(((bf16*)(F.ws + WS_OF)) + (size_t)row * D + col), bb = *(const u32x4*)(((bf16*)(F.ws + WS_OB)) + (size_t)row * D + col), rr = *(const u32x4*)(((bf16*)(F.ws + WS_PROJ)) + (size_t)row * NP + C_GR + col);
            float o[8] = {bflo(a.x) + bflo(bb.x), bfhi(a.x) + bfhi(bb.x), bflo(a.y) + bflo(bb.y), bfhi(a.y) + bfhi(bb.y), bflo(a.z) + bflo(bb.z), bfhi(a.z) + bfhi(bb.z), bflo(a.w) + bflo(bb.w), bfhi(a.w) + bfhi(bb.w)};
            const float r[8] = {bflo(rr.x), bfhi(rr.x), bflo(rr.y), bfhi(rr.y), bflo(rr.z), bfhi(rr.z), bflo(rr.w), bfhi(rr.w)};
            float ss = 0.f;
#pragma unroll
            for (int e = 0; e < 8; ++e) ss += o[e] * o[e];
            const float rstd = 1.0f / sqrtf(wave_sum(ss) * (1.0f / 512.0f) + EPS);
            const float gn[8] = {gn0.x, gn0.y, gn0.z, gn0.w, gn1.x, gn1.y, gn1.z, gn1.w};
#pragma unroll
            for (int e = 0; e < 8; ++e) o[e] = o[e] * rstd * gn[e] * siluf_(r[e]);
            u32x4 w; w.x = pk2(o[0], o[1]); w.y = pk2(o[2], o[3]); w.z = pk2(o[4], o[5]); w.w = pk2(o[6], o[7]);
            *(u32x4*)(((bf16*)(F.ws + WS_OBR)) + (size_t)row * D + col) = w; }
#pragma unroll
        for (int j = 0; j < 4; ++j) { const int col = j * 512 + 8 * lane;
            const u32x4 a = *(const u32x4*)(((bf16*)(F.ws + WS_HS)) + (size_t)row * D + col), bb = *(const u32x4*)(((bf16*)(F.ws + WS_HS)) + ((size_t)M + row) * D + col), yy = *(const u32x4*)(((bf16*)(F.ws + WS_PROJ)) + (size_t)row * NP + C_LY + col);
            float o[8] = {bflo(a.x) + bflo(bb.x), bfhi(a.x) + bfhi(bb.x), bflo(a.y) + bflo(bb.y), bfhi(a.y) + bfhi(bb.y), bflo(a.z) + bflo(bb.z), bfhi(a.z) + bfhi(bb.z), bflo(a.w) + bflo(bb.w), bfhi(a.w) + bfhi(bb.w)};
            const float y[8] = {bflo(yy.x), bfhi(yy.x), bflo(yy.y), bfhi(yy.y), bflo(yy.z), bfhi(yy.z), bflo(yy.w), bfhi(yy.w)};
#pragma unroll
            for (int e = 0; e < 8; ++e) o[e] *= gelu_tanh(y[e]);
            u32x4 w; w.x = pk2(o[0], o[1]); w.y = pk2(o[2], o[3]); w.z = pk2(o[4], o[5]); w.w = pk2(o[6], o[7]);
            *(u32x4*)(((bf16*)(F.ws + WS_OBR)) + ((size_t)2 * M + row) * D + col) = w; }
    }
}
}

using namespace mk;
constexpr int N_PHASES = 42;
typedef KArgs Args;

__global__ void __launch_bounds__(NTHR, 2) hybrid_fwd(Args args) {
    extern __shared__ __attribute__((aligned(16))) unsigned char lds_raw[];
    Frame F;
    F.lds = (LAS unsigned char*)lds_raw;
    F.tid = threadIdx.x; F.lane = F.tid & 63; F.wave = __builtin_amdgcn_readfirstlane(F.tid >> 6);
    F.G = gridDim.x; { const int bx = blockIdx.x; F.vcu = (F.G % 8 == 0) ? (bx % 8) * (F.G / 8) + bx / 8 : bx; }
    F.ka = &args; F.ws = args.ws;
    unsigned char* ws = args.ws;
    volatile LAS unsigned* MISC = (volatile LAS unsigned*)(F.lds + MISC_OFF);
    if (F.tid < 64) MISC[F.tid] = 0u;
    __syncthreads();
    const int lo = args.ph_lo, hi = args.ph_hi;
    XcdBarrier bar; bar.bar = (unsigned*)(ws + WS_CTL) + CW_BAR; bar.x = 0; bar.st = nullptr;
    if (hi - lo > 1) bar = xcd_barrier_post((unsigned*)(ws + WS_CTL) + CW_BAR, MISC + 8);
#define IN(k) (lo <= (k) && (k) < hi)
#define SEAM(k) do { if (hi > (k) + 1) xcd_barrier(bar); } while (0)
    const int c_id = (int)blockIdx.x;

    if (IN(0)) { if constexpr (EN(0)) phase_prologue(F); if constexpr (RP(0)) { __syncthreads(); phase_prologue(F); } SEAM(0); }
    for (int l = 0; l < DEPTH; ++l) {
        const int pb = 1 + 10 * l;
        const float* modl = ((float*)(F.ws + WS_MOD)) + (size_t)l * 5 * (6 * D);
        if (IN(pb + 0)) { if constexpr (EN(1)) phase_norm(F, l, F.ka->in[I_NMIX] + (size_t)l * D, 0, 1, l > 0); if constexpr (RP(1)) phase_norm(F, l, F.ka->in[I_NMIX] + (size_t)l * D, 0, 1, l > 0); SEAM(pb + 0); }
        if (IN(pb + 1)) {
            pg8::Gemm g{((bf16*)(F.ws + WS_U)), (const bf16*)(ws + WS_WIN + l * WIN_L), M, NINP, D}; pg8::StaticOrder S; S.init(M, NINP, F.G, c_id);
            pg8::EpiProj E{((bf16*)(F.ws + WS_PROJ)), ((float*)(F.ws + WS_DEC))};
            if constexpr (EN(2)) pg8::gemm_phase<pg8::EpiProj, pg8::StaticOrder, true, true>(F.lds, g, S, E);
            if constexpr (RP(2)) pg8::gemm_phase<pg8::EpiProj, pg8::StaticOrder, true, true>(F.lds, g, S, E);
            SEAM(pb + 1); }
        if (IN(pb + 2)) { if constexpr (EN(3)) prep_attn(F, l); if constexpr (EN(4)) prep_gla(F, l); if constexpr (RP(4)) { __syncthreads(); prep_gla(F, l); } __syncthreads(); if constexpr (EN(5)) prep_lru(F, l); if constexpr (RP(5)) { __syncthreads(); prep_lru(F, l); } SEAM(pb + 2); }
        if (IN(pb + 3)) { phase_mix(F); if constexpr (RP(6)) { __syncthreads(); phase_mix(F); } SEAM(pb + 3); }
        if (IN(pb + 4)) { if constexpr (EN(9)) phase_post(F, l); if constexpr (RP(9)) phase_post(F, l); SEAM(pb + 4); }
        if (IN(pb + 5)) {
            pg8::Gemm g{((bf16*)(F.ws + WS_OBR)), (const bf16*)(ws + WS_WBR + l * WBR_L), 3 * M, 3 * D, D}; pg8::BranchOrder S; S.init(F.G, c_id);
            pg8::EpiBranch E{((bf16*)(F.ws + WS_PROJ)), F.ka->in[I_BMERGE] + (size_t)l * 3 * D, ((bf16*)(F.ws + WS_MG))};
            if constexpr (EN(10)) pg8::gemm_phase<pg8::EpiBranch, pg8::BranchOrder, true, true>(F.lds, g, S, E);
            if constexpr (RP(10)) pg8::gemm_phase<pg8::EpiBranch, pg8::BranchOrder, true, true>(F.lds, g, S, E);
            SEAM(pb + 5); }
        if (IN(pb + 6)) {
            pg8::Gemm g{((bf16*)(F.ws + WS_MG)), (const bf16*)(ws + WS_WOUT + l * WOUT_L), M, D, D}; pg8::StaticOrder S; S.init(M, D, F.G, c_id);
            pg8::EpiRes E{((bf16*)(F.ws + WS_Y)), modl + 2 * D};
            if constexpr (EN(11)) pg8::gemm_phase<pg8::EpiRes, pg8::StaticOrder, true, true>(F.lds, g, S, E);
            if constexpr (RP(11)) { pg8::EpiRes E2{((bf16*)(F.ws + WS_Y)), modl + 2 * D}; pg8::gemm_phase<pg8::EpiRes, pg8::StaticOrder, true, true>(F.lds, g, S, E2); }
            SEAM(pb + 6); }
        if (IN(pb + 7)) { phase_norm(F, l, F.ka->in[I_NFFN] + (size_t)l * D, 3, 4, true); SEAM(pb + 7); }
        if (IN(pb + 8)) {
            pg8::Gemm g{((bf16*)(F.ws + WS_U)), (const bf16*)(ws + WS_WF1 + l * WF1_L), M, NF1, D}; pg8::StaticOrder S; S.init(M, NF1, F.G, c_id);
            pg8::EpiSwiglu E{((bf16*)(F.ws + WS_ACT))};
            if constexpr (EN(12)) pg8::gemm_phase<pg8::EpiSwiglu, pg8::StaticOrder, true, true>(F.lds, g, S, E);
            if constexpr (RP(12)) pg8::gemm_phase<pg8::EpiSwiglu, pg8::StaticOrder, true, true>(F.lds, g, S, E);
            SEAM(pb + 8); }
        if (IN(pb + 9)) {
            pg8::Gemm g{((bf16*)(F.ws + WS_ACT)), (const bf16*)(ws + WS_WF2 + l * WF2_L), M, D, FF}; pg8::StaticOrder S; S.init(M, D, F.G, c_id);
            pg8::EpiRes E{((bf16*)(F.ws + WS_Y)), modl + 5 * D};
            if constexpr (EN(13)) pg8::gemm_phase<pg8::EpiRes, pg8::StaticOrder, true, true>(F.lds, g, S, E);
            if constexpr (RP(13)) { pg8::EpiRes E2{((bf16*)(F.ws + WS_Y)), modl + 5 * D}; pg8::gemm_phase<pg8::EpiRes, pg8::StaticOrder, true, true>(F.lds, g, S, E2); }
            SEAM(pb + 9); }
    }
    if (IN(41)) { if constexpr (EN(14)) phase_final(F); }
#undef IN
#undef SEAM
}

#ifndef MK_LAUNCH_PER_PHASE
#define MK_LAUNCH_PER_PHASE 0
#endif
extern "C" void kernel_launch(void* const* d_in, const int* in_sizes, int n_in, void* d_out, int out_size, void* d_ws, size_t ws_size, hipStream_t stream) {
    static int grid = 0;
    if (grid == 0) {
        if (n_in != N_INPUTS || out_size != NB * TL * D || ws_size < WS_END) { fprintf(stderr, "kernel_launch: shape mismatch n_in %d out %d ws %zu (need %zu)\n", n_in, out_size, ws_size, (size_t)WS_END); grid = -1; return; }
        int dev = 0, cus = 0, per_cu = 0;
        if (hipGetDevice(&dev) != hipSuccess || hipDeviceGetAttribute(&cus, hipDeviceAttributeMultiprocessorCount, dev) != hipSuccess) { grid = -1; return; }
        if (hipFuncSetAttribute((const void*)hybrid_fwd, hipFuncAttributeMaxDynamicSharedMemorySize, LDS_BYTES) != hipSuccess) { fprintf(stderr, "kernel_launch: hipFuncSetAttribute failed\n"); grid = -1; return; }
        if (hipOccupancyMaxActiveBlocksPerMultiprocessor(&per_cu, (const void*)hybrid_fwd, NTHR, LDS_BYTES) != hipSuccess || per_cu < 1) fprintf(stderr, "kernel_launch: occupancy query says %d\n", per_cu);
        (void)hipGetLastError();
        grid = cus;
        if (grid != 256) fprintf(stderr, "kernel_launch: %d CUs (built for 256)\n", grid);
    }
    if (grid < 0) return;
    (void)hipMemsetAsync((char*)d_ws + WS_CTL, 0, CTL_ZERO_BYTES, stream);
    Args a{};
    for (int i = 0; i < N_INPUTS; ++i) a.in[i] = (const float*)d_in[i];
    a.out = (float*)d_out; a.ws = (unsigned char*)d_ws;
#if MK_LAUNCH_PER_PHASE
    for (int p = 0; p < N_PHASES; ++p) { a.ph_lo = p; a.ph_hi = p + 1; hipLaunchKernelGGL(hybrid_fwd, dim3(grid), dim3(NTHR), LDS_BYTES, stream, a); }
#else
    a.ph_lo = 0; a.ph_hi = N_PHASES; hipLaunchKernelGGL(hybrid_fwd, dim3(grid), dim3(NTHR), LDS_BYTES, stream, a);
#endif
    const hipError_t le = hipPeekAtLastError();
    if (le != hipSuccess) fprintf(stderr, "kernel_launch: launch failed: %s\n", hipGetErrorName(le));
}
```

Before: 10.15 ms.

## Split-K context tiles in residual GEMMs, pad K stride, skip last-layer context work

```diff
diff --git a/kernel.hip b/kernel.hip
--- a/kernel.hip
+++ b/kernel.hip
@@ -16,17 +16,17 @@
 __host__ __device__ __forceinline__ void stage_rc(int b, int& R, int& C) { const int st = b / 1024, sb = b % 1024, swz = sb ^ (((sb >> 9) & 1) << 5); R = (st >> 1) * 16 + swz / 64; C = (st & 1) * 32 + (swz % 64) / 2; }
 __host__ __device__ __forceinline__ int perm32(int rho) { const int n = rho >> 4, i = rho & 15; return 8 * (i >> 2) + 4 * n + (i & 3); }
 
-struct Unit { int pm, pn; };
-struct Gemm { const bf16_t* A; const bf16_t* Bt; int M, N, K; };
+struct Unit { int pm, pn, k0, nk, aux; };
+struct Gemm { const bf16_t* A; const bf16_t* Bt; int M, N, K, ld; };
 
 struct StaticOrder {
-    int nM, nN, nwg, G, c;
-    __host__ __device__ void init(int M, int N, int G_, int c_) { nM = M / BM; nN = N / BM; nwg = nM * nN; G = G_; c = c_; }
-    __host__ __device__ bool next(int i, Unit& u) const {
+    int nM, nN, nwg, G, c, nt, lat;
+    __host__ __device__ __forceinline__ void init(int M, int N, int G_, int c_, int nt_, int lat_ = 0) { nM = M / BM; nN = N / BM; nwg = nM * nN; G = G_; c = c_; nt = nt_; lat = lat_; }
+    __host__ __device__ __forceinline__ bool next(int i, Unit& u) const {
         const long L = (long)i * G + c; if (L >= nwg) return false;
         int wgid = (int)L; { const int q = nwg / NXCD, r = nwg % NXCD, xcd = wgid % NXCD, off = wgid / NXCD; wgid = (xcd < r ? xcd * (q + 1) : r * (q + 1) + (xcd - r) * q) + off; }
         const int nig = WGM * nN, gid = wgid / nig, fm = gid * WGM, gsz = (nM - fm) < WGM ? (nM - fm) : WGM;
-        u.pm = fm + ((wgid % nig) % gsz); u.pn = (wgid % nig) / gsz; return true;
+        u.pm = fm + ((wgid % nig) % gsz); u.pn = (wgid % nig) / gsz; u.k0 = 0; u.nk = nt; u.aux = -1; if (lat) u.pm = 9 * (u.pm >> 3) + (u.pm & 7); return true;
     }
     __device__ __forceinline__ void a_ready(const Unit&) const {}
     __device__ __forceinline__ void done(const Unit&) const {}
@@ -37,13 +37,13 @@
 __device__ __forceinline__ void gemm_phase(PG8_LAS unsigned char* lds, const Gemm g, const Sched& S, const Epi& E) {
     int tid_ = threadIdx.x; asm volatile("" : "+v"(tid_));
     const int tid = tid_, wid = __builtin_amdgcn_readfirstlane(tid >> 6), lane = tid & 63, wr = wid >> 2, wc = wid & 3, fr = lane & 15, fq = lane >> 4;
-    const int K = g.K, nt = K / BK;
+    const int LD = g.ld;
     unsigned voffA[2], voffB[2];
 #pragma unroll
     for (int i = 0; i < 2; ++i) { int R, C; stage_rc(tid * 16 + i * 8192, R, C); const int Rb = Epi::PERM ? ((R & ~31) + perm32(R & 31)) : R;
-        voffA[i] = (unsigned)(R * K + C) * 2u; voffB[i] = (unsigned)(Rb * K + C) * 2u; }
+        voffA[i] = (unsigned)(R * LD + C) * 2u; voffB[i] = (unsigned)(Rb * LD + C) * 2u; }
     const size_t kstep = (size_t)(BK * 2);
-    const size_t hstep = (size_t)HALF * K * 2;
+    const size_t hstep = (size_t)HALF * LD * 2;
     const size_t tstep = 2 * hstep;
     const unsigned ldsw = (unsigned)wid * 1024u;
     const int aoff = lds_byte(wr * 64 + fr, fq * 8), boff = lds_byte(wc * 32 + fr, fq * 8);
@@ -71,7 +71,7 @@
 #pragma unroll
                 for (int n = 0; n < 2; ++n) acc[a][b][m][n] = (f32x4){0.f, 0.f, 0.f, 0.f};
     bf16x8 At[4][2], B0[2][2], B1[2][2];
-    const char* cA = (const char*)g.A + (size_t)cur.pm * tstep; const char* cB = (const char*)g.Bt + (size_t)cur.pn * tstep;
+    const char* cA = (const char*)g.A + (size_t)cur.pm * tstep + (size_t)cur.k0 * kstep; const char* cB = (const char*)g.Bt + (size_t)cur.pn * tstep + (size_t)cur.k0 * kstep;
     S.a_ready(cur);
     if constexpr (SP2) {
         PG8_STAGE(PG8_SB(0, 0), cB, voffB); PG8_STAGE(PG8_SB(0, 1), cB + hstep, voffB); PG8_STAGE(PG8_SA(0, 0), cA, voffA); PG8_STAGE(PG8_SA(0, 1), cA + hstep, voffA);
@@ -88,7 +88,8 @@
     }
     for (;;) {
         const bool has_next = S.next(ui + 1, nxt);
-        const char* nA = has_next ? (const char*)g.A + (size_t)nxt.pm * tstep : cA; const char* nB = has_next ? (const char*)g.Bt + (size_t)nxt.pn * tstep : cB;
+        const char* nA = has_next ? (const char*)g.A + (size_t)nxt.pm * tstep + (size_t)nxt.k0 * kstep : cA; const char* nB = has_next ? (const char*)g.Bt + (size_t)nxt.pn * tstep + (size_t)nxt.k0 * kstep : cB;
+        const int nt = cur.nk;
         for (int t = 0; t < nt; t += 2) {
             const bool last = (t == nt - 2);
             const char* a1 = cA + (size_t)(t + 1) * kstep;
@@ -241,7 +242,7 @@
 typedef unsigned u32x4 __attribute__((ext_vector_type(4)));
 
 constexpr int D = 2048, NB = 4, TL = 2048, LC = 256, TT = 2304, M = NB * TT, DEPTH = 4;
-constexpr int NIN = 19488, NP = 19456, NINP = 19712, FF = 5632, NF1 = 11264;
+constexpr int NIN = 19488, NP = 19456, NINP = 19712, FF = 5632, NF1 = 11264, KP = 2112;
 constexpr int C_GQ = 0, C_GK = 1024, C_GV = 2048, C_GR = 4096, C_AQ = 6144, C_AK = 8192, C_AV = 8704, C_LX = 9216, C_LY = 11264, C_GATE = 13312;
 constexpr float EPS = 1e-6f;
 constexpr int NWAVES = 8, NTHR = 512;
@@ -252,19 +253,20 @@
 constexpr size_t MiB = 1u << 20;
 constexpr size_t WS_CTL = 0, CTL_ZERO_BYTES = 1 * MiB;
 constexpr size_t WS_MOD = 1 * MiB, WS_ROPE = 2 * MiB, WS_DEC = 4 * MiB, WS_DL = 6 * MiB, WS_WL = 8 * MiB;
-constexpr size_t WS_WIN = 16 * MiB, WIN_L = 77 * MiB;
-constexpr size_t WS_WBR = 324 * MiB, WBR_L = 24 * MiB;
-constexpr size_t WS_WOUT = 420 * MiB, WOUT_L = 8 * MiB;
-constexpr size_t WS_WF1 = 452 * MiB, WF1_L = 44 * MiB;
-constexpr size_t WS_WF2 = 628 * MiB, WF2_L = 22 * MiB;
-constexpr size_t WS_H = 716 * MiB, WS_U = 788 * MiB, WS_PROJ = 824 * MiB;
-constexpr size_t WS_QD = 1166 * MiB, QD_ONE = 18 * MiB;
-constexpr size_t WS_OF = 1274 * MiB, WS_OB = 1310 * MiB;
-constexpr size_t WS_LA = 1346 * MiB, ACT36 = 36 * MiB;
-constexpr size_t WS_HS = 1490 * MiB;
-constexpr size_t WS_OBR = 1562 * MiB;
-constexpr size_t WS_MF = 1670 * MiB, WS_Y = WS_MF, WS_MG = 1742 * MiB, WS_ACT = 1778 * MiB, WS_END = 1877 * MiB;
-static_assert((size_t)NINP * D * 2 == WIN_L && (size_t)M * NP * 2 == 342 * MiB && (size_t)M * D * 4 == 72 * MiB && (size_t)M * FF * 2 == 99 * MiB, "ws map");
+constexpr size_t WS_WIN = 16 * MiB, WIN_L = 80 * MiB;
+constexpr size_t WS_WBR = 336 * MiB, WBR_L = 25 * MiB;
+constexpr size_t WS_WOUT = 436 * MiB, WOUT_L = 9 * MiB;
+constexpr size_t WS_WF1 = 472 * MiB, WF1_L = 46 * MiB;
+constexpr size_t WS_WF2 = 656 * MiB, WF2_L = 22 * MiB;
+constexpr size_t WS_H = 744 * MiB, WS_U = 816 * MiB  , WS_PROJ = 854 * MiB;
+constexpr size_t WS_QD = 1196 * MiB, QD_ONE = 18 * MiB;
+constexpr size_t WS_OF = 1304 * MiB, WS_OB = 1340 * MiB;
+constexpr size_t WS_LA = 1376 * MiB, ACT36 = 36 * MiB;
+constexpr size_t WS_HS = 1520 * MiB;
+constexpr size_t WS_OBR = 1592 * MiB;
+constexpr size_t WS_MF = 1704 * MiB, WS_Y = WS_MF, WS_MG = 1776 * MiB  , WS_ACT = 1814 * MiB, WS_SLAB = 1913 * MiB  , WS_END = 1977 * MiB;
+static_assert((size_t)NINP * KP * 2 <= WIN_L && (size_t)6144 * KP * 2 <= WBR_L && (size_t)2048 * KP * 2 <= WOUT_L && (size_t)NF1 * KP * 2 <= WF1_L && (size_t)M * KP * 2 <= 38 * MiB && (size_t)3 * M * KP * 2 <= 112 * MiB, "ws map (padded)");
+static_assert((size_t)M * NP * 2 == 342 * MiB && (size_t)M * D * 4 == 72 * MiB && (size_t)M * FF * 2 == 99 * MiB, "ws map");
 constexpr int CW_BAR = 4096;
 
 constexpr int LDS_MAIN = 155648, MISC_OFF = LDS_MAIN, LDS_BYTES = LDS_MAIN + 256;
@@ -353,11 +355,11 @@
 #pragma unroll
                     for (int e = 0; e < 4; ++e) { acc[ai][bj][m][0][e] *= xa[e]; acc[ai][bj][m][1][e] *= xa[4 + e]; } }
                 if (m & 1) asm volatile("" ::: "memory"); }
-        if (n == 2) { bf16_t* ob = MG + (size_t)pm * BM * 2048; const unsigned ooff = (unsigned)((wr * 64 + fr) * 2048 + col0);
+        if (n == 2) { bf16_t* ob = MG + (size_t)pm * BM * mk::KP; const unsigned ooff = (unsigned)((wr * 64 + fr) * mk::KP + col0);
 #pragma unroll
             for (int ai = 0; ai < 2; ++ai)
 #pragma unroll
-                for (int m = 0; m < 4; ++m) { const unsigned oo = ooff + (unsigned)((ai * HALF + m * 16) * 2048);
+                for (int m = 0; m < 4; ++m) { const unsigned oo = ooff + (unsigned)((ai * HALF + m * 16) * mk::KP);
 #pragma unroll
                     for (int bj = 0; bj < 2; ++bj) { const f32x4 v0 = acc[ai][bj][m][0], v1 = acc[ai][bj][m][1];
                         u32x4 w; w.x = cvt_pk_bf16(v0[0], v0[1]); w.y = cvt_pk_bf16(v0[2], v0[3]); w.z = cvt_pk_bf16(v1[0], v1[1]); w.w = cvt_pk_bf16(v1[2], v1[3]);
@@ -366,24 +368,30 @@
 };
 struct EpiRes {
     static constexpr bool PERM = true, AFTER_DRAIN = false;
-    bf16_t* Y; const float* gate;
+    bf16_t* Y; const float* gate; float* SLAB;
     __device__ __forceinline__ bool keep(const Unit&) const { return false; }
     __device__ __forceinline__ void operator()(const f32x4 (&acc)[2][2][4][2], const Unit& u, int wr, int wc, int fr, int fq) const {
         const int b = u.pm / 9, rt = (u.pm - 9 * b) < 8 ? b : 4;
-        const int row0 = u.pm * BM + wr * 64 + fr, col0 = u.pn * BM + wc * 32 + 8 * fq;
-        f32x4 gv[2][2];
-#pragma unroll
-        for (int bj = 0; bj < 2; ++bj)
-#pragma unroll
-            for (int q = 0; q < 2; ++q) gv[bj][q] = *(const f32x4*)(gate + rt * 12288 + col0 + bj * HALF + 4 * q);
-#pragma unroll
-        for (int ai = 0; ai < 2; ++ai)
-#pragma unroll
-            for (int m = 0; m < 4; ++m) { bf16_t* yp = Y + (size_t)(row0 + ai * HALF + m * 16) * 2048 + col0;
-#pragma unroll
-                for (int bj = 0; bj < 2; ++bj) { const f32x4 v0 = acc[ai][bj][m][0] * gv[bj][0], v1 = acc[ai][bj][m][1] * gv[bj][1];
-                    u32x4 w; w.x = cvt_pk_bf16(v0[0], v0[1]); w.y = cvt_pk_bf16(v0[2], v0[3]); w.z = cvt_pk_bf16(v1[0], v1[1]); w.w = cvt_pk_bf16(v1[2], v1[3]);
-                    *(u32x4*)(yp + bj * HALF) = w; } }
+        const int col0 = u.pn * BM + wc * 32 + 8 * fq;
+        const float* gp = gate + rt * 12288 + col0;
+        if (u.aux < 0) { bf16_t* yb = Y + (size_t)u.pm * BM * 2048; const unsigned yo = (unsigned)((wr * 64 + fr) * 2048 + col0);
+#pragma unroll
+            for (int bj = 0; bj < 2; ++bj) { const f32x4 g0 = *(const f32x4*)(gp + bj * HALF), g1 = *(const f32x4*)(gp + bj * HALF + 4);
+#pragma unroll
+                for (int ai = 0; ai < 2; ++ai)
+#pragma unroll
+                    for (int m = 0; m < 4; ++m) { const f32x4 v0 = acc[ai][bj][m][0] * g0, v1 = acc[ai][bj][m][1] * g1;
+                        u32x4 w; w.x = cvt_pk_bf16(v0[0], v0[1]); w.y = cvt_pk_bf16(v0[2], v0[3]); w.z = cvt_pk_bf16(v1[0], v1[1]); w.w = cvt_pk_bf16(v1[2], v1[3]);
+                        *(u32x4*)(yb + yo + (unsigned)((ai * HALF + m * 16) * 2048 + bj * HALF)) = w; } }
+        } else { float* sb = SLAB + ((size_t)u.aux * 1024 + b * 256) * 2048; const unsigned so_ = (unsigned)((wr * 64 + fr) * 2048 + col0);
+#pragma unroll
+            for (int bj = 0; bj < 2; ++bj) { const f32x4 g0 = *(const f32x4*)(gp + bj * HALF), g1 = *(const f32x4*)(gp + bj * HALF + 4);
+#pragma unroll
+                for (int ai = 0; ai < 2; ++ai)
+#pragma unroll
+                    for (int m = 0; m < 4; ++m) { float* rp = sb + so_ + (unsigned)((ai * HALF + m * 16) * 2048 + bj * HALF);
+                        *(f32x4*)rp = acc[ai][bj][m][0] * g0; *(f32x4*)(rp + 4) = acc[ai][bj][m][1] * g1; } }
+        }
     }
 };
 struct EpiSwiglu {
@@ -404,10 +412,32 @@
                 *(u32x4*)(ACT + (size_t)(row0 + ai * HALF + m * 16) * mk::FF + col0) = w; }
     }
 };
+struct EpiNull { static constexpr bool PERM = true, AFTER_DRAIN = false; float* sink;
+    __device__ __forceinline__ bool keep(const Unit&) const { return false; }
+    __device__ __forceinline__ void operator()(const f32x4 (&acc)[2][2][4][2], const Unit& u, int wr, int wc, int fr, int fq) const { f32x4 t = {0.f, 0.f, 0.f, 0.f};
+#pragma unroll
+        for (int a = 0; a < 2; ++a)
+#pragma unroll
+            for (int b = 0; b < 2; ++b)
+#pragma unroll
+                for (int m = 0; m < 4; ++m) { t += acc[a][b][m][0]; t += acc[a][b][m][1]; }
+        if (t[0] + t[1] + t[2] + t[3] == 1.2345e-30f) sink[0] = 1.f; } };
 struct BranchOrder {
     StaticOrder so;
-    __device__ void init(int G, int c) { so.init(mk::M, 2048, G, c); }
-    __device__ bool next(int i, Unit& u) const { const int it = i / 3, n = i - 3 * it; if (!so.next(it, u)) return false; u.pm += 36 * n; u.pn += 8 * n; return true; }
+    __device__ __forceinline__ void init(int G, int c, int lat) { so.init(lat ? 8192 : mk::M, 2048, G, c, 32, lat); }
+    __device__ __forceinline__ bool next(int i, Unit& u) const { const int it = i / 3, n = i - 3 * it; if (!so.next(it, u)) return false; u.pm += 36 * n; u.pn += 8 * n; return true; }
+    __device__ __forceinline__ void a_ready(const Unit&) const {}
+    __device__ __forceinline__ void done(const Unit&) const {}
+};
+struct ResOrder {
+    int G, c, nt, lat;
+    __device__ __forceinline__ void init(int G_, int c_, int nt_, int lat_) { G = G_; c = c_; nt = nt_; lat = lat_; }
+    __device__ __forceinline__ bool next(int i, Unit& u) const {
+        int L = i * G + c + (lat ? 256 : 0); if (L >= 512) return false;
+        const bool piece = L < 256; const int ct = L >> 3, j = L & 7, t = L - 256, lp = t >> 3;
+        const int pk0 = nt == 32 ? 4 * j : (j < 4 ? 12 * j : 48 + 10 * (j - 4)), pnk = nt == 32 ? 4 : (j < 4 ? 12 : 10);
+        u.pm = piece ? 9 * (ct >> 3) + 8 : 9 * (lp >> 3) + (lp & 7); u.pn = piece ? (ct & 7) : (t & 7); u.aux = piece ? j : -1; u.k0 = piece ? pk0 : 0; u.nk = piece ? pnk : nt;
+        return true; }
     __device__ __forceinline__ void a_ready(const Unit&) const {}
     __device__ __forceinline__ void done(const Unit&) const {}
 };
@@ -418,7 +448,7 @@
 constexpr int DH = 128, NW = 8, QBLK = 32, KVBLK = 64;
 constexpr float SCALE = 0.088388347648318440f;
 constexpr float THR = 8.f;
-constexpr int LDQ = NP, LDK = NP, LDO = D;
+constexpr int LDQ = NP, LDK = NP, LDO = KP;
 constexpr int SHM_V = KVBLK * DH * 2, SHM_K = KVBLK * DH * 2, SHM_ATTN = 2 * SHM_V + 2 * SHM_K + NW * 64 * 4;
 #define KSWZ(row, colB) ((row) * 256 + ((colB) ^ (((row) & 7) << 4)))
 #define SBAR() __builtin_amdgcn_sched_barrier(0)
@@ -579,16 +609,16 @@
     for (int it = gw; it < DEPTH * IT_LAYER; it += NGW) {
         const int l = it / IT_LAYER; int r = it - l * IT_LAYER;
         if (r < IT_WIN) { const int kb = r / 609, nb = r - kb * 609, ns = 32 * nb; const int nd = ns < 6144 ? ns : (ns < 6176 ? 19456 + (ns - 6144) : ns - 32);
-            transpose_item(F.ka->in[I_WIN] + (size_t)l * D * NIN, NIN, (bf16*)(ws + WS_WIN + l * WIN_L), D, 64 * kb, ns, nd, scr, lane); continue; }
+            transpose_item(F.ka->in[I_WIN] + (size_t)l * D * NIN, NIN, (bf16*)(ws + WS_WIN + l * WIN_L), KP, 64 * kb, ns, nd, scr, lane); continue; }
         r -= IT_WIN;
         if (r < IT_WBR) { const int n = r / 2048, rr = r - n * 2048, kb = rr >> 6, nb = rr & 63;
-            transpose_item(F.ka->in[I_WBR] + ((size_t)l * 3 + n) * D * D, D, (bf16*)(ws + WS_WBR + l * WBR_L), D, 64 * kb, 32 * nb, n * 2048 + 32 * nb, scr, lane); continue; }
+            transpose_item(F.ka->in[I_WBR] + ((size_t)l * 3 + n) * D * D, D, (bf16*)(ws + WS_WBR + l * WBR_L), KP, 64 * kb, 32 * nb, n * 2048 + 32 * nb, scr, lane); continue; }
         r -= IT_WBR;
         if (r < IT_WOUT) { const int kb = r >> 6, nb = r & 63;
-            transpose_item(F.ka->in[I_WOUT] + (size_t)l * D * D, D, (bf16*)(ws + WS_WOUT + l * WOUT_L), D, 64 * kb, 32 * nb, 32 * nb, scr, lane); continue; }
+            transpose_item(F.ka->in[I_WOUT] + (size_t)l * D * D, D, (bf16*)(ws + WS_WOUT + l * WOUT_L), KP, 64 * kb, 32 * nb, 32 * nb, scr, lane); continue; }
         r -= IT_WOUT;
         if (r < IT_WF1) { const int kb = r / 352, nb = r - kb * 352, ns = 32 * nb; const int up = ns >= FF ? 1 : 0, j = ns - up * FF; const int nd = (j >> 7) * 256 + up * 128 + (j & 127);
-            transpose_item(F.ka->in[I_WF1] + (size_t)l * D * NF1, NF1, (bf16*)(ws + WS_WF1 + l * WF1_L), D, 64 * kb, ns, nd, scr, lane); continue; }
+            transpose_item(F.ka->in[I_WF1] + (size_t)l * D * NF1, NF1, (bf16*)(ws + WS_WF1 + l * WF1_L), KP, 64 * kb, ns, nd, scr, lane); continue; }
         r -= IT_WF1;
         if (r < IT_WF2) { const int kb = r >> 6, nb = r & 63;
             transpose_item(F.ka->in[I_WF2] + (size_t)l * FF * D, D, (bf16*)(ws + WS_WF2 + l * WF2_L), FF, 64 * kb, 32 * nb, 32 * nb, scr, lane); continue; }
@@ -599,7 +629,7 @@
             transpose_item(W, 128, ((bf16*)(F.ws + WS_WL)) + ((size_t)l * 16 + n) * 512 * 128, 128, 64 * kb, 32 * nb, (dir * 2 + gate) * 128 + 32 * nb, scr, lane); }
     }
     for (int i = gw * 64 + lane; i < DEPTH * 224 * 256; i += NGW * 64) { const int l = i / (224 * 256), r = i - l * 224 * 256;
-        *(u32x4*)((bf16*)(ws + WS_WIN + l * WIN_L) + (size_t)NIN * D + (size_t)r * 8) = (u32x4){0u, 0u, 0u, 0u}; }
+        *(u32x4*)((bf16*)(ws + WS_WIN + l * WIN_L) + (size_t)(NIN + (r >> 8)) * KP + (size_t)(r & 255) * 8) = (u32x4){0u, 0u, 0u, 0u}; }
     for (int row = gw; row < M; row += NGW) { const int b = row / TT, t = row - b * TT;
         const f32x4* src = (const f32x4*)(t < TL ? F.ka->in[I_X] + ((size_t)b * TL + t) * D : F.ka->in[I_CTX] + ((size_t)b * LC + (t - TL)) * D);
         f32x4* dst = (f32x4*)(((float*)(F.ws + WS_H)) + (size_t)row * D);
@@ -629,21 +659,30 @@
     }
 }
 
-__device__ __forceinline__ void phase_norm(Frame& F, int l, const float* gain, int i_shift, int i_scale, bool has_y) {
+__device__ __forceinline__ void phase_norm(Frame& F, int l, const float* gain, int i_shift, int i_scale, int ymode, int lat_only) {
     refresh(F);
     const int gw = F.vcu * NWAVES + F.wave, NGW = F.G * NWAVES, lane = F.lane;
     for (int row = gw; row < M; row += NGW) { const int b = row / TT, t = row - b * TT, rt = t < TL ? b : 4;
+        if (lat_only && t >= TL) continue;
         f32x4* hp = (f32x4*)(((float*)(F.ws + WS_H)) + (size_t)row * D); f32x4 v[8]; float ss = 0.f;
 #pragma unroll
         for (int j = 0; j < 8; ++j) v[j] = hp[lane + 64 * j];
-        if (has_y) { const u32x2* yp = (const u32x2*)(((bf16*)(F.ws + WS_Y)) + (size_t)row * D);
-#pragma unroll
-            for (int j = 0; j < 8; ++j) { const u32x2 y = yp[lane + 64 * j]; v[j].x += bflo(y.x); v[j].y += bfhi(y.x); v[j].z += bflo(y.y); v[j].w += bfhi(y.y); hp[lane + 64 * j] = v[j]; } }
+        if (ymode != 0) {
+            if (t < TL) { const u32x2* yp = (const u32x2*)(((bf16*)(F.ws + WS_Y)) + (size_t)row * D);
+#pragma unroll
+                for (int j = 0; j < 8; ++j) { const u32x2 y = yp[lane + 64 * j]; v[j].x += bflo(y.x); v[j].y += bfhi(y.x); v[j].z += bflo(y.y); v[j].w += bfhi(y.y); } }
+            else { const f32x4* sp = (const f32x4*)(((float*)(F.ws + WS_SLAB)) + ((size_t)b * 256 + (t - TL)) * D);
+#pragma unroll
+                for (int p = 0; p < 8; ++p)
+#pragma unroll
+                    for (int j = 0; j < 8; ++j) v[j] += sp[(size_t)p * (1024 * D / 4) + lane + 64 * j]; }
+#pragma unroll
+            for (int j = 0; j < 8; ++j) hp[lane + 64 * j] = v[j]; }
 #pragma unroll
         for (int j = 0; j < 8; ++j) ss += (v[j].x * v[j].x + v[j].y * v[j].y) + (v[j].z * v[j].z + v[j].w * v[j].w);
         const float rstd = 1.0f / sqrtf(wave_sum(ss) * (1.0f / D) + EPS);
         const float* mod = ((float*)(F.ws + WS_MOD)) + ((size_t)l * 5 + rt) * (6 * D);
-        u32x2* up = (u32x2*)(((bf16*)(F.ws + WS_U)) + (size_t)row * D);
+        u32x2* up = (u32x2*)(((bf16*)(F.ws + WS_U)) + (size_t)row * KP);
 #pragma unroll
         for (int j = 0; j < 8; ++j) { const int c4 = lane + 64 * j; const f32x4 g = ((const f32x4*)gain)[c4], sc = ((const f32x4*)(mod + i_scale * D))[c4], sh = ((const f32x4*)(mod + i_shift * D))[c4];
             const f32x4 o = (v[j] * rstd * g) * (sc + 1.0f) + sh; u32x2 w; w.x = pk2(o.x, o.y); w.y = pk2(o.z, o.w); up[c4] = w; } }
@@ -885,12 +924,12 @@
 __device__ __forceinline__ void attn_unit_latent(Frame& F, int idx) {
     const int qb = idx & 7, g = (idx >> 3) & 3, kvh = (idx >> 5) & 3, b = idx >> 7, h = kvh * 4 + g;
     const size_t r0 = (size_t)b * TT + 256 * qb, k0 = (size_t)b * TT;
-    att::attn_dense_body(((bf16*)(F.ws + WS_PROJ)) + r0 * NP + C_AQ + h * 128, ((bf16*)(F.ws + WS_PROJ)) + k0 * NP + C_AK + kvh * 128, ((bf16*)(F.ws + WS_PROJ)) + k0 * NP + C_AV + kvh * 128, ((bf16*)(F.ws + WS_OBR)) + (size_t)M * D + r0 * D + h * 128, TT, (char*)F.lds);
+    att::attn_dense_body(((bf16*)(F.ws + WS_PROJ)) + r0 * NP + C_AQ + h * 128, ((bf16*)(F.ws + WS_PROJ)) + k0 * NP + C_AK + kvh * 128, ((bf16*)(F.ws + WS_PROJ)) + k0 * NP + C_AV + kvh * 128, ((bf16*)(F.ws + WS_OBR)) + ((size_t)M + r0) * KP + h * 128, TT, (char*)F.lds);
     __syncthreads();
 }
 __device__ __forceinline__ void attn_unit_ctx(Frame& F, int idx) {
     const int h = idx & 15, b = idx >> 4, kvh = h >> 2; const size_t r0 = (size_t)b * TT + TL;
-    att::attn_dense_body(((bf16*)(F.ws + WS_PROJ)) + r0 * NP + C_AQ + h * 128, ((bf16*)(F.ws + WS_PROJ)) + r0 * NP + C_AK + kvh * 128, ((bf16*)(F.ws + WS_PROJ)) + r0 * NP + C_AV + kvh * 128, ((bf16*)(F.ws + WS_OBR)) + (size_t)M * D + r0 * D + h * 128, LC, (char*)F.lds);
+    att::attn_dense_body(((bf16*)(F.ws + WS_PROJ)) + r0 * NP + C_AQ + h * 128, ((bf16*)(F.ws + WS_PROJ)) + r0 * NP + C_AK + kvh * 128, ((bf16*)(F.ws + WS_PROJ)) + r0 * NP + C_AV + kvh * 128, ((bf16*)(F.ws + WS_OBR)) + ((size_t)M + r0) * KP + h * 128, LC, (char*)F.lds);
     __syncthreads();
 }
 __device__ __forceinline__ void phase_mix(Frame& F) {
@@ -904,11 +943,12 @@
       else if (nshort <= 0) { for (int it = w2; it < 128; it += NA) lru_scan_unit(F, it); for (int it = w2; it < 64; it += NA) attn_unit_ctx(F, it); } }
 }
 
-__device__ __forceinline__ void phase_post(Frame& F, int l) {
+__device__ __forceinline__ void phase_post(Frame& F, int l, int lat_only) {
     refresh(F);
     const int gw = F.vcu * NWAVES + F.wave, NGW = F.G * NWAVES, lane = F.lane;
     f32x4 gn0 = *(const f32x4*)(F.ka->in[I_GNG] + l * 512 + 8 * lane), gn1 = *(const f32x4*)(F.ka->in[I_GNG] + l * 512 + 8 * lane + 4);
     for (int row = gw; row < M; row += NGW) {
+        if (lat_only && (row % TT) >= TL) continue;
 #pragma unroll
         for (int hd = 0; hd < 4; ++hd) { const int col = hd * 512 + 8 * lane;
             const u32x4 a = *(const u32x4*)(((bf16*)(F.ws + WS_OF)) + (size_t)row * D + col), bb = *(const u32x4*)(((bf16*)(F.ws + WS_OB)) + (size_t)row * D + col), rr = *(const u32x4*)(((bf16*)(F.ws + WS_PROJ)) + (size_t)row * NP + C_GR + col);
@@ -922,7 +962,7 @@
 #pragma unroll
             for (int e = 0; e < 8; ++e) o[e] = o[e] * rstd * gn[e] * siluf_(r[e]);
             u32x4 w; w.x = pk2(o[0], o[1]); w.y = pk2(o[2], o[3]); w.z = pk2(o[4], o[5]); w.w = pk2(o[6], o[7]);
-            *(u32x4*)(((bf16*)(F.ws + WS_OBR)) + (size_t)row * D + col) = w; }
+            *(u32x4*)(((bf16*)(F.ws + WS_OBR)) + (size_t)row * KP + col) = w; }
 #pragma unroll
         for (int j = 0; j < 4; ++j) { const int col = j * 512 + 8 * lane;
             const u32x4 a = *(const u32x4*)(((bf16*)(F.ws + WS_HS)) + (size_t)row * D + col), bb = *(const u32x4*)(((bf16*)(F.ws + WS_HS)) + ((size_t)M + row) * D + col), yy = *(const u32x4*)(((bf16*)(F.ws + WS_PROJ)) + (size_t)row * NP + C_LY + col);
@@ -931,7 +971,7 @@
 #pragma unroll
             for (int e = 0; e < 8; ++e) o[e] *= gelu_tanh(y[e]);
             u32x4 w; w.x = pk2(o[0], o[1]); w.y = pk2(o[2], o[3]); w.z = pk2(o[4], o[5]); w.w = pk2(o[6], o[7]);
-            *(u32x4*)(((bf16*)(F.ws + WS_OBR)) + ((size_t)2 * M + row) * D + col) = w; }
+            *(u32x4*)(((bf16*)(F.ws + WS_OBR)) + ((size_t)2 * M + row) * KP + col) = w; }
     }
 }
 }
@@ -961,41 +1001,42 @@
     if (IN(0)) { if constexpr (EN(0)) phase_prologue(F); if constexpr (RP(0)) { __syncthreads(); phase_prologue(F); } SEAM(0); }
     for (int l = 0; l < DEPTH; ++l) {
         const int pb = 1 + 10 * l;
+        const int lastl = (l == DEPTH - 1) ? 1 : 0;
         const float* modl = ((float*)(F.ws + WS_MOD)) + (size_t)l * 5 * (6 * D);
-        if (IN(pb + 0)) { if constexpr (EN(1)) phase_norm(F, l, F.ka->in[I_NMIX] + (size_t)l * D, 0, 1, l > 0); if constexpr (RP(1)) phase_norm(F, l, F.ka->in[I_NMIX] + (size_t)l * D, 0, 1, l > 0); SEAM(pb + 0); }
+        if (IN(pb + 0)) { if constexpr (EN(1)) phase_norm(F, l, F.ka->in[I_NMIX] + (size_t)l * D, 0, 1, l > 0 ? 2 : 0, 0); if constexpr (RP(1)) phase_norm(F, l, F.ka->in[I_NMIX] + (size_t)l * D, 0, 1, 0, 0); SEAM(pb + 0); }
         if (IN(pb + 1)) {
-            pg8::Gemm g{((bf16*)(F.ws + WS_U)), (const bf16*)(ws + WS_WIN + l * WIN_L), M, NINP, D}; pg8::StaticOrder S; S.init(M, NINP, F.G, c_id);
+            pg8::Gemm g{((bf16*)(F.ws + WS_U)), (const bf16*)(ws + WS_WIN + l * WIN_L), M, NINP, D, KP}; pg8::StaticOrder S; S.init(M, NINP, F.G, c_id, 32);
             pg8::EpiProj E{((bf16*)(F.ws + WS_PROJ)), ((float*)(F.ws + WS_DEC))};
             if constexpr (EN(2)) pg8::gemm_phase<pg8::EpiProj, pg8::StaticOrder, true, true>(F.lds, g, S, E);
             if constexpr (RP(2)) pg8::gemm_phase<pg8::EpiProj, pg8::StaticOrder, true, true>(F.lds, g, S, E);
             SEAM(pb + 1); }
         if (IN(pb + 2)) { if constexpr (EN(3)) prep_attn(F, l); if constexpr (EN(4)) prep_gla(F, l); if constexpr (RP(4)) { __syncthreads(); prep_gla(F, l); } __syncthreads(); if constexpr (EN(5)) prep_lru(F, l); if constexpr (RP(5)) { __syncthreads(); prep_lru(F, l); } SEAM(pb + 2); }
         if (IN(pb + 3)) { phase_mix(F); if constexpr (RP(6)) { __syncthreads(); phase_mix(F); } SEAM(pb + 3); }
-        if (IN(pb + 4)) { if constexpr (EN(9)) phase_post(F, l); if constexpr (RP(9)) phase_post(F, l); SEAM(pb + 4); }
+        if (IN(pb + 4)) { if constexpr (EN(9)) phase_post(F, l, lastl); if constexpr (RP(9)) phase_post(F, l, lastl); SEAM(pb + 4); }
         if (IN(pb + 5)) {
-            pg8::Gemm g{((bf16*)(F.ws + WS_OBR)), (const bf16*)(ws + WS_WBR + l * WBR_L), 3 * M, 3 * D, D}; pg8::BranchOrder S; S.init(F.G, c_id);
+            pg8::Gemm g{((bf16*)(F.ws + WS_OBR)), (const bf16*)(ws + WS_WBR + l * WBR_L), 3 * M, 3 * D, D, KP}; pg8::BranchOrder S; S.init(F.G, c_id, lastl);
             pg8::EpiBranch E{((bf16*)(F.ws + WS_PROJ)), F.ka->in[I_BMERGE] + (size_t)l * 3 * D, ((bf16*)(F.ws + WS_MG))};
             if constexpr (EN(10)) pg8::gemm_phase<pg8::EpiBranch, pg8::BranchOrder, true, true>(F.lds, g, S, E);
             if constexpr (RP(10)) pg8::gemm_phase<pg8::EpiBranch, pg8::BranchOrder, true, true>(F.lds, g, S, E);
             SEAM(pb + 5); }
         if (IN(pb + 6)) {
-            pg8::Gemm g{((bf16*)(F.ws + WS_MG)), (const bf16*)(ws + WS_WOUT + l * WOUT_L), M, D, D}; pg8::StaticOrder S; S.init(M, D, F.G, c_id);
-            pg8::EpiRes E{((bf16*)(F.ws + WS_Y)), modl + 2 * D};
-            if constexpr (EN(11)) pg8::gemm_phase<pg8::EpiRes, pg8::StaticOrder, true, true>(F.lds, g, S, E);
-            if constexpr (RP(11)) { pg8::EpiRes E2{((bf16*)(F.ws + WS_Y)), modl + 2 * D}; pg8::gemm_phase<pg8::EpiRes, pg8::StaticOrder, true, true>(F.lds, g, S, E2); }
+            pg8::Gemm g{((bf16*)(F.ws + WS_MG)), (const bf16*)(ws + WS_WOUT + l * WOUT_L), M, D, D, KP}; pg8::ResOrder S; S.init(F.G, F.vcu, 32, lastl);
+            pg8::EpiRes E{((bf16*)(F.ws + WS_Y)), modl + 2 * D, ((float*)(F.ws + WS_SLAB))};
+            if constexpr (EN(11)) pg8::gemm_phase<pg8::EpiRes, pg8::ResOrder, true, true>(F.lds, g, S, E);
+            if constexpr (RP(11)) pg8::gemm_phase<pg8::EpiRes, pg8::ResOrder, true, true>(F.lds, g, S, E);
             SEAM(pb + 6); }
-        if (IN(pb + 7)) { phase_norm(F, l, F.ka->in[I_NFFN] + (size_t)l * D, 3, 4, true); SEAM(pb + 7); }
+        if (IN(pb + 7)) { phase_norm(F, l, F.ka->in[I_NFFN] + (size_t)l * D, 3, 4, 2, lastl); SEAM(pb + 7); }
         if (IN(pb + 8)) {
-            pg8::Gemm g{((bf16*)(F.ws + WS_U)), (const bf16*)(ws + WS_WF1 + l * WF1_L), M, NF1, D}; pg8::StaticOrder S; S.init(M, NF1, F.G, c_id);
+            pg8::Gemm g{((bf16*)(F.ws + WS_U)), (const bf16*)(ws + WS_WF1 + l * WF1_L), M, NF1, D, KP}; pg8::StaticOrder S; S.init(lastl ? 8192 : M, NF1, F.G, c_id, 32, lastl);
             pg8::EpiSwiglu E{((bf16*)(F.ws + WS_ACT))};
             if constexpr (EN(12)) pg8::gemm_phase<pg8::EpiSwiglu, pg8::StaticOrder, true, true>(F.lds, g, S, E);
             if constexpr (RP(12)) pg8::gemm_phase<pg8::EpiSwiglu, pg8::StaticOrder, true, true>(F.lds, g, S, E);
             SEAM(pb + 8); }
         if (IN(pb + 9)) {
-            pg8::Gemm g{((bf16*)(F.ws + WS_ACT)), (const bf16*)(ws + WS_WF2 + l * WF2_L), M, D, FF}; pg8::StaticOrder S; S.init(M, D, F.G, c_id);
-            pg8::EpiRes E{((bf16*)(F.ws + WS_Y)), modl + 5 * D};
-            if constexpr (EN(13)) pg8::gemm_phase<pg8::EpiRes, pg8::StaticOrder, true, true>(F.lds, g, S, E);
-            if constexpr (RP(13)) { pg8::EpiRes E2{((bf16*)(F.ws + WS_Y)), modl + 5 * D}; pg8::gemm_phase<pg8::EpiRes, pg8::StaticOrder, true, true>(F.lds, g, S, E2); }
+            pg8::Gemm g{((bf16*)(F.ws + WS_ACT)), (const bf16*)(ws + WS_WF2 + l * WF2_L), M, D, FF, FF}; pg8::ResOrder S; S.init(F.G, F.vcu, 88, lastl);
+            pg8::EpiRes E{((bf16*)(F.ws + WS_Y)), modl + 5 * D, ((float*)(F.ws + WS_SLAB))};
+            if constexpr (EN(13)) pg8::gemm_phase<pg8::EpiRes, pg8::ResOrder, true, true>(F.lds, g, S, E);
+            if constexpr (RP(13)) pg8::gemm_phase<pg8::EpiRes, pg8::ResOrder, true, true>(F.lds, g, S, E);
             SEAM(pb + 9); }
     }
     if (IN(41)) { if constexpr (EN(14)) phase_final(F); }
```

New measurement: 9.788 ms. 3.6% less time.
